# Performance work log

Hardware: AMD Instinct MI355X
Metric: run time of the kernel (lower is better)

## Reference

```python
"""Hybrid interleaved autoregressive decoder trunk of DEPTH layers.

Layer i uses token mixer (i mod 3) alone, followed by a dense squared-ReLU MLP:
  0: stick-breaking attention (sigmoid break probabilities, log-space cumulative sums, strictly causal)
  1: S5 diagonal complex state-space layer (groups of 16 channels share a 64-dim complex state) + GLU
  2: DSA sparse attention: lightweight ReLU token indexer selects top-k causal keys, which are gathered
Every sub-layer: pre-RMSNorm, adaLN shift/scale from the conditioning vector c, gated residual add.

Inputs:  x (BATCH, SEQ, D_MODEL) f32, c (BATCH, D_MODEL) f32, positions (BATCH, SEQ) int32,
         per-layer parameters stacked along a leading layer (or per-mixer-layer) axis.
Output:  (BATCH, SEQ, D_MODEL).
"""
import math
import jax, jax.numpy as jnp
from jax import lax

D_MODEL = 2048
BATCH = 4
SEQ = 4096
DEPTH = 4

N_MIXERS = 3
HEAD_DIM = 128
N_HEADS = D_MODEL // HEAD_DIM
ROPE_THETA = 10000.0
D_FF = 4 * D_MODEL
EPS = 1e-6
SB_Q_BLOCK = 128
S5_GROUP = 16
S5_GROUPS = D_MODEL // S5_GROUP
S5_STATE = 64
S5_CHUNK = 128
S5_DT_MIN = 0.001
S5_DT_MAX = 0.1
IDX_HEADS = 16
IDX_DIM = 64
DSA_TOPK_MAX = 256
DSA_Q_BLOCK = 32
DSA_IN = 3 * D_MODEL + IDX_HEADS * IDX_DIM + IDX_DIM + IDX_HEADS


def rmsnorm(x, g):
    xf = x.astype(jnp.float32)
    y = xf * lax.rsqrt(jnp.mean(xf * xf, axis=-1, keepdims=True) + EPS)
    return (y * g.astype(jnp.float32)).astype(x.dtype)


def rope(x, positions):
    d = x.shape[-1]
    inv_freq = ROPE_THETA ** (-jnp.arange(0, d, 2, dtype=jnp.float32) / d)
    ang = positions.astype(jnp.float32)[..., None] * inv_freq
    cos = jnp.cos(ang)[:, :, None, :]
    sin = jnp.sin(ang)[:, :, None, :]
    xf = x.astype(jnp.float32)
    x1, x2 = xf[..., : d // 2], xf[..., d // 2:]
    return jnp.concatenate([x1 * cos - x2 * sin, x2 * cos + x1 * sin], axis=-1).astype(x.dtype)


def modulate(h, shift, scale):
    return h * (1 + scale[:, None, :]) + shift[:, None, :]


def sq_relu_mlp(h, w1, w2):
    a = jax.nn.relu(h @ w1)
    return (a * a) @ w2


def stick_breaking_mixer(h, w_in, q_gain, k_gain, w_out):
    B, S, _ = h.shape
    q, k, v = jnp.split(h @ w_in, 3, axis=-1)
    q = rmsnorm(q.reshape(B, S, N_HEADS, HEAD_DIM), q_gain)
    k = rmsnorm(k.reshape(B, S, N_HEADS, HEAD_DIM), k_gain)
    v = v.reshape(B, S, N_HEADS, HEAD_DIM)
    nb = S // SB_Q_BLOCK
    qb = q.reshape(B, nb, SB_Q_BLOCK, N_HEADS, HEAD_DIM).transpose(1, 0, 3, 2, 4)
    kpos = jnp.arange(S)
    scale = HEAD_DIM ** -0.5

    def block(args):
        qblk, start = args
        qpos = start + jnp.arange(SB_Q_BLOCK)
        z = jnp.einsum('bhtd,bshd->bhts', qblk, k, preferred_element_type=jnp.float32) * scale
        causal = kpos[None, :] < qpos[:, None]
        log_not = jnp.where(causal, jax.nn.log_sigmoid(-z), 0.0)
        later = lax.cumsum(log_not, axis=3, reverse=True) - log_not
        w = jnp.where(causal, jnp.exp(jax.nn.log_sigmoid(z) + later), 0.0)
        return jnp.einsum('bhts,bshd->bthd', w.astype(v.dtype), v)

    starts = jnp.arange(nb) * SB_Q_BLOCK
    o = lax.map(block, (qb, starts))
    o = o.transpose(1, 0, 2, 3, 4).reshape(B, S, D_MODEL)
    return o @ w_out


def s5_mixer(h, w_in, lam_re, lam_im, log_dt, b_re, b_im, c_re, c_im, d_skip, w_glu):
    B, S, _ = h.shape
    u = h @ w_in
    ug = u.astype(jnp.float32).reshape(B, S, S5_GROUPS, S5_GROUP)
    dt = jnp.exp(log_dt.astype(jnp.float32))[:, None]
    lr = lam_re.astype(jnp.float32)
    li = lam_im.astype(jnp.float32)
    mag = jnp.exp(lr * dt)
    ar = mag * jnp.cos(li * dt)
    ai = mag * jnp.sin(li * dt)
    den = lr * lr + li * li
    fr = ((ar - 1.0) * lr + ai * li) / den
    fi = (ai * lr - (ar - 1.0) * li) / den
    br_ = b_re.astype(jnp.float32)
    bi_ = b_im.astype(jnp.float32)
    bbr = fr[..., None] * br_ - fi[..., None] * bi_
    bbi = fr[..., None] * bi_ + fi[..., None] * br_
    cr = c_re.astype(jnp.float32)
    ci = c_im.astype(jnp.float32)

    def combine(e1, e2):
        a1r, a1i, b1r, b1i = e1
        a2r, a2i, b2r, b2i = e2
        return (a1r * a2r - a1i * a2i, a1r * a2i + a1i * a2r,
                a2r * b1r - a2i * b1i + b2r, a2r * b1i + a2i * b1r + b2i)

    nc = S // S5_CHUNK
    uc = ug.reshape(B, nc, S5_CHUNK, S5_GROUPS, S5_GROUP).transpose(1, 0, 2, 3, 4)

    def chunk_step(carry, u_chunk):
        hr0, hi0 = carry
        bur = jnp.einsum('btgc,gpc->btgp', u_chunk, bbr)
        bui = jnp.einsum('btgc,gpc->btgp', u_chunk, bbi)
        a_r = jnp.broadcast_to(ar, bur.shape)
        a_i = jnp.broadcast_to(ai, bur.shape)
        pr, pi, sr, si = lax.associative_scan(combine, (a_r, a_i, bur, bui), axis=1)
        hr = sr + pr * hr0[:, None] - pi * hi0[:, None]
        hi = si + pr * hi0[:, None] + pi * hr0[:, None]
        y = jnp.einsum('btgp,gcp->btgc', hr, cr) - jnp.einsum('btgp,gcp->btgc', hi, ci)
        return (hr[:, -1], hi[:, -1]), y

    h0 = jnp.zeros((B, S5_GROUPS, S5_STATE), jnp.float32)
    _, ys = lax.scan(chunk_step, (h0, h0), uc)
    y = ys.transpose(1, 0, 2, 3, 4).reshape(B, S, D_MODEL)
    y = y + d_skip.astype(jnp.float32) * u.astype(jnp.float32)
    z = jax.nn.gelu(y).astype(h.dtype)
    a, g = jnp.split(z @ w_glu, 2, axis=-1)
    return a * jax.nn.sigmoid(g)


def dsa_mixer(h, positions, w_in, q_gain, k_gain, w_out):
    B, S, _ = h.shape
    D = D_MODEL
    cuts = [D, 2 * D, 3 * D, 3 * D + IDX_HEADS * IDX_DIM, 3 * D + IDX_HEADS * IDX_DIM + IDX_DIM]
    q, k, v, qi, ki, wi = jnp.split(h @ w_in, cuts, axis=-1)
    q = rope(rmsnorm(q.reshape(B, S, N_HEADS, HEAD_DIM), q_gain), positions)
    k = rope(rmsnorm(k.reshape(B, S, N_HEADS, HEAD_DIM), k_gain), positions)
    v = v.reshape(B, S, N_HEADS, HEAD_DIM)
    qi = rope(qi.reshape(B, S, IDX_HEADS, IDX_DIM), positions)
    ki = rope(ki.reshape(B, S, 1, IDX_DIM), positions)[:, :, 0]
    wi = wi * IDX_HEADS ** -0.5
    topk = min(DSA_TOPK_MAX, S // 4)
    nb = S // DSA_Q_BLOCK
    qb = q.reshape(B, nb, DSA_Q_BLOCK, N_HEADS, HEAD_DIM).transpose(1, 0, 2, 3, 4)
    qib = qi.reshape(B, nb, DSA_Q_BLOCK, IDX_HEADS, IDX_DIM).transpose(1, 0, 2, 3, 4)
    wib = wi.reshape(B, nb, DSA_Q_BLOCK, IDX_HEADS).transpose(1, 0, 2, 3)
    kpos = jnp.arange(S)
    gather = jax.vmap(lambda arr, idx: arr[idx])

    def block(args):
        qblk, qiblk, wiblk, start = args
        qpos = start + jnp.arange(DSA_Q_BLOCK)
        rel = jnp.einsum('bthd,bsd->bths', qiblk, ki, preferred_element_type=jnp.float32) * IDX_DIM ** -0.5
        score = jnp.einsum('bth,bths->bts', wiblk.astype(jnp.float32), jax.nn.relu(rel))
        causal = kpos[None, :] <= qpos[:, None]
        score = jnp.where(causal[None], score, -jnp.inf)
        _, idx = lax.top_k(score, topk)
        valid = idx <= qpos[None, :, None]
        k_sel = gather(k, idx)
        v_sel = gather(v, idx)
        logits = jnp.einsum('bthd,btkhd->bhtk', qblk, k_sel, preferred_element_type=jnp.float32) * HEAD_DIM ** -0.5
        logits = jnp.where(valid[:, None], logits, -jnp.inf)
        p = jax.nn.softmax(logits, axis=-1)
        return jnp.einsum('bhtk,btkhd->bthd', p.astype(v.dtype), v_sel)

    starts = jnp.arange(nb) * DSA_Q_BLOCK
    o = lax.map(block, (qb, qib, wib, starts))
    o = o.transpose(1, 0, 2, 3, 4).reshape(B, S, D_MODEL)
    return o @ w_out


def setup_inputs(seed: int = 0) -> dict:
    key = jax.random.key(seed)
    ks = iter(jax.random.split(key, 32))
    f32 = jnp.float32

    def nrm(shape, scale):
        return jax.random.normal(next(ks), shape, f32) * scale

    D = D_MODEL
    n_sb = len(range(0, DEPTH, N_MIXERS))
    n_s5 = len(range(1, DEPTH, N_MIXERS))
    n_dsa = len(range(2, DEPTH, N_MIXERS))
    G, P, Gc = S5_GROUPS, S5_STATE, S5_GROUP
    x = nrm((BATCH, SEQ, D), 1.0)
    c = nrm((BATCH, D), 1.0)
    positions = jnp.tile(jnp.arange(SEQ, dtype=jnp.int32)[None, :], (BATCH, 1))
    ln1_g = 1.0 + nrm((DEPTH, D), 0.01)
    ln2_g = 1.0 + nrm((DEPTH, D), 0.01)
    ada_w = nrm((DEPTH, D, 6 * D), 0.5 * D ** -0.5)
    ada_b = nrm((DEPTH, 6 * D), 0.02)
    mlp_w1 = nrm((DEPTH, D, D_FF), D ** -0.5)
    mlp_w2 = nrm((DEPTH, D_FF, D), D_FF ** -0.5)
    sb_w_in = nrm((n_sb, D, 3 * D), D ** -0.5)
    sb_q_gain = 1.0 + nrm((n_sb, HEAD_DIM), 0.01)
    sb_k_gain = 1.0 + nrm((n_sb, HEAD_DIM), 0.01)
    sb_w_out = nrm((n_sb, D, D), D ** -0.5)
    s5_w_in = nrm((n_s5, D, D), D ** -0.5)
    s5_lambda_re = -0.5 + nrm((n_s5, G, P), 0.01)
    s5_lambda_im = jnp.pi * jnp.arange(P, dtype=f32)[None, None, :] + nrm((n_s5, G, P), 0.01)
    s5_log_dt = jax.random.uniform(next(ks), (n_s5, G), f32, math.log(S5_DT_MIN), math.log(S5_DT_MAX))
    s5_b_re = nrm((n_s5, G, P, Gc), Gc ** -0.5)
    s5_b_im = nrm((n_s5, G, P, Gc), Gc ** -0.5)
    s5_c_re = nrm((n_s5, G, Gc, P), P ** -0.5)
    s5_c_im = nrm((n_s5, G, Gc, P), P ** -0.5)
    s5_d = nrm((n_s5, D), 1.0)
    s5_w_glu = nrm((n_s5, D, 2 * D), D ** -0.5)
    dsa_w_in = nrm((n_dsa, D, DSA_IN), D ** -0.5)
    dsa_q_gain = 1.0 + nrm((n_dsa, HEAD_DIM), 0.01)
    dsa_k_gain = 1.0 + nrm((n_dsa, HEAD_DIM), 0.01)
    dsa_w_out = nrm((n_dsa, D, D), D ** -0.5)
    return {"x": x, "c": c, "positions": positions,
            "ln1_g": ln1_g, "ln2_g": ln2_g, "ada_w": ada_w, "ada_b": ada_b,
            "mlp_w1": mlp_w1, "mlp_w2": mlp_w2,
            "sb_w_in": sb_w_in, "sb_q_gain": sb_q_gain, "sb_k_gain": sb_k_gain, "sb_w_out": sb_w_out,
            "s5_w_in": s5_w_in, "s5_lambda_re": s5_lambda_re, "s5_lambda_im": s5_lambda_im,
            "s5_log_dt": s5_log_dt, "s5_b_re": s5_b_re, "s5_b_im": s5_b_im,
            "s5_c_re": s5_c_re, "s5_c_im": s5_c_im, "s5_d": s5_d, "s5_w_glu": s5_w_glu,
            "dsa_w_in": dsa_w_in, "dsa_q_gain": dsa_q_gain, "dsa_k_gain": dsa_k_gain, "dsa_w_out": dsa_w_out}


def reference(x, c, positions, ln1_g, ln2_g, ada_w, ada_b, mlp_w1, mlp_w2,
              sb_w_in, sb_q_gain, sb_k_gain, sb_w_out,
              s5_w_in, s5_lambda_re, s5_lambda_im, s5_log_dt, s5_b_re, s5_b_im,
              s5_c_re, s5_c_im, s5_d, s5_w_glu,
              dsa_w_in, dsa_q_gain, dsa_k_gain, dsa_w_out):
    cond = jax.nn.silu(c)
    counts = [0, 0, 0]
    for i in range(DEPTH):
        mod = cond @ ada_w[i] + ada_b[i]
        sh1, sc1, g1, sh2, sc2, g2 = jnp.split(mod, 6, axis=-1)
        h = modulate(rmsnorm(x, ln1_g[i]), sh1, sc1)
        kind = i % N_MIXERS
        j = counts[kind]
        counts[kind] += 1
        if kind == 0:
            y = stick_breaking_mixer(h, sb_w_in[j], sb_q_gain[j], sb_k_gain[j], sb_w_out[j])
        elif kind == 1:
            y = s5_mixer(h, s5_w_in[j], s5_lambda_re[j], s5_lambda_im[j], s5_log_dt[j],
                         s5_b_re[j], s5_b_im[j], s5_c_re[j], s5_c_im[j], s5_d[j], s5_w_glu[j])
        else:
            y = dsa_mixer(h, positions, dsa_w_in[j], dsa_q_gain[j], dsa_k_gain[j], dsa_w_out[j])
        x = x + g1[:, None, :] * y
        h = modulate(rmsnorm(x, ln2_g[i]), sh2, sc2)
        x = x + g2[:, None, :] * sq_relu_mlp(h, mlp_w1[i], mlp_w2[i])
    return x
```

## Files before the change

kernel.hip:

```cpp
#include <hip/hip_runtime.h>
#include <cstdio>
#include <cstdint>
#define WGM_QKV 4
#define WGM_S5U 4
#define WGM_OUT 4
#define WGM_GLU 4
#define WGM_W1 4
#define WGM_W2 4
#define REP_ATT_SB 1
#define REP_ATT_DSA 1
#define SB_STAG false
#define DSA_VARIANT 0
#define REP_LN 1
#define REP_IDX 1
#define REP_SEL 1
#define REP_CARRY 1
#define REP_MLP 1
#define MLP_VARIANT 1
#define REP_W1 1
#define REP_W2 1
#define REP_MOD 1
#define REP_TR 1
#define REP_PRO 1
#define REP_S5PRE 1
#define REP_QKV 1
#define EPI_NULL 0
#define REP_S5A 1
#define REP_S5B 1
#define REP_S5U 1
#define REP_OUT 1
namespace pg8 {
#define PG8_LAS __attribute__((address_space(3)))
typedef unsigned short bf16_t;
typedef short bf16x8 __attribute__((ext_vector_type(8)));
typedef float f32x4 __attribute__((ext_vector_type(4)));
typedef unsigned u32x4 __attribute__((ext_vector_type(4)));
constexpr int BM = 256, BK = 64, HALF = 128, HTB = HALF * BK * 2  , STAGE_BYTES = 8 * HTB, NXCD = 8, WGM = 4;

__host__ __device__ __forceinline__ int lds_byte(int r, int c) { const int st = (r >> 4) * 2 + (c >> 5), rr = r & 15, cc = c & 31, ob = rr * 64 + cc * 2; return st * 1024 + (ob ^ (((ob >> 9) & 1) << 5)); }
__host__ __device__ __forceinline__ void stage_rc(int b, int& R, int& C) { const int st = b / 1024, sb = b % 1024, swz = sb ^ (((sb >> 9) & 1) << 5); R = (st >> 1) * 16 + swz / 64; C = (st & 1) * 32 + (swz % 64) / 2; }
__host__ __device__ __forceinline__ int perm32(int rho) { const int n = rho >> 4, i = rho & 15; return 8 * (i >> 2) + 4 * n + (i & 3); }

struct Unit { int pm, pn; };
struct Gemm { const bf16_t* A; const bf16_t* Bt; int M, N, K; int lda, ldb; };

struct StaticOrder {
    int nM, nN, nwg, G, c, wgm;
    __host__ __device__ void init(int M, int N, int G_, int c_, int wgm_ = WGM) { nM = M / BM; nN = N / BM; nwg = nM * nN; G = G_; c = c_; wgm = wgm_; }
    __host__ __device__ bool next(int i, Unit& u) const {
        const long L = (long)i * G + c; if (L >= nwg) return false;
        int wgid = (int)L; { const int q = nwg / NXCD, r = nwg % NXCD, xcd = wgid % NXCD, off = wgid / NXCD; wgid = (xcd < r ? xcd * (q + 1) : r * (q + 1) + (xcd - r) * q) + off; }
        const int nig = wgm * nN, gid = wgid / nig, fm = gid * wgm, gsz = (nM - fm) < wgm ? (nM - fm) : wgm;
        u.pm = fm + ((wgid % nig) % gsz); u.pn = (wgid % nig) / gsz; return true;
    }
    __device__ __forceinline__ void a_ready(const Unit&) const {}
    __device__ __forceinline__ void done(const Unit&) const {}
};
__device__ __forceinline__ unsigned cvt_pk_bf16(float lo, float hi) { unsigned r; asm volatile("v_cvt_pk_bf16_f32 %0, %1, %2" : "=v"(r) : "v"(lo), "v"(hi)); return r; }
typedef float f32x2 __attribute__((ext_vector_type(2)));
typedef unsigned u32x2 __attribute__((ext_vector_type(2)));
struct EpiF32 {
    static constexpr bool PERM = false, AFTER_DRAIN = false;
    float* C; int ldc;
    __device__ __forceinline__ void operator()(const f32x4 (&acc)[2][2][4][2], const Unit& u, int wr, int wc, int fr, int fq) const {
        const int row0 = u.pm * BM + wr * 64 + fr, col0 = u.pn * BM + wc * 32 + 4 * fq;
#pragma unroll
        for (int ai = 0; ai < 2; ++ai)
#pragma unroll
            for (int m = 0; m < 4; ++m) { float* rowp = C + (size_t)(row0 + ai * HALF + m * 16) * ldc + col0;
#pragma unroll
                for (int bj = 0; bj < 2; ++bj)
#pragma unroll
                    for (int n = 0; n < 2; ++n) *(f32x4*)(rowp + bj * HALF + n * 16) = acc[ai][bj][m][n]; }
    }
};
typedef _Float16 h16x8 __attribute__((ext_vector_type(8)));
typedef _Float16 h16x4 __attribute__((ext_vector_type(4)));
struct EpiRes {
    static constexpr bool PERM = true, AFTER_DRAIN = false;
    const void* base; void* out; const float* gate; int gpitch; int in_f32, out_f32;
    __device__ __forceinline__ void operator()(const f32x4 (&acc)[2][2][4][2], const Unit& u, int wr, int wc, int fr, int fq) const {
        const int row0 = u.pm * BM + wr * 64 + fr, col0 = u.pn * BM + wc * 32 + 8 * fq;
        const float* gp = gate + (size_t)(u.pm >> 4) * gpitch + col0;
        f32x4 gv[2][2];
#pragma unroll
        for (int bj = 0; bj < 2; ++bj)
#pragma unroll
            for (int n = 0; n < 2; ++n) gv[bj][n] = *(const f32x4*)(gp + bj * HALF + n * 4);
#pragma unroll
        for (int ai = 0; ai < 2; ++ai)
#pragma unroll
            for (int m = 0; m < 4; ++m) { const size_t off = (size_t)(row0 + ai * HALF + m * 16) * 2048 + col0;
#pragma unroll
                for (int bj = 0; bj < 2; ++bj) { f32x4 b0, b1;
                    if (in_f32) { b0 = *(const f32x4*)((const float*)base + off + bj * HALF); b1 = *(const f32x4*)((const float*)base + off + bj * HALF + 4); }
                    else { const h16x8 hv = *(const h16x8*)((const _Float16*)base + off + bj * HALF);
                        b0 = (f32x4){(float)hv[0], (float)hv[1], (float)hv[2], (float)hv[3]}; b1 = (f32x4){(float)hv[4], (float)hv[5], (float)hv[6], (float)hv[7]}; }
                    const f32x4 r0 = b0 + gv[bj][0] * acc[ai][bj][m][0], r1 = b1 + gv[bj][1] * acc[ai][bj][m][1];
                    if (out_f32) { *(f32x4*)((float*)out + off + bj * HALF) = r0; *(f32x4*)((float*)out + off + bj * HALF + 4) = r1; }
                    else { h16x8 o; o[0] = (_Float16)r0[0]; o[1] = (_Float16)r0[1]; o[2] = (_Float16)r0[2]; o[3] = (_Float16)r0[3]; o[4] = (_Float16)r1[0]; o[5] = (_Float16)r1[1]; o[6] = (_Float16)r1[2]; o[7] = (_Float16)r1[3];
                        *(h16x8*)((_Float16*)out + off + bj * HALF) = o; } }
                if (m == 3) asm volatile("" ::: "memory"); }
    }
};
struct EpiRelu2 {
    static constexpr bool PERM = true, AFTER_DRAIN = false;
    bf16_t* O; int ldc; int skip = 0;
    __device__ __forceinline__ void operator()(const f32x4 (&acc)[2][2][4][2], const Unit& u, int wr, int wc, int fr, int fq) const {
        if (skip) return;
        const int row0 = u.pm * BM + wr * 64 + fr, col0 = u.pn * BM + wc * 32 + 8 * fq;
#pragma unroll
        for (int ai = 0; ai < 2; ++ai)
#pragma unroll
            for (int m = 0; m < 4; ++m) { bf16_t* rowp = O + (size_t)(row0 + ai * HALF + m * 16) * ldc + col0;
#pragma unroll
                for (int bj = 0; bj < 2; ++bj) { f32x4 v0 = acc[ai][bj][m][0], v1 = acc[ai][bj][m][1];
#pragma unroll
                    for (int j = 0; j < 4; ++j) { const float a = fmaxf(v0[j], 0.f), b = fmaxf(v1[j], 0.f); v0[j] = a * a; v1[j] = b * b; }
                    u32x4 w; w.x = cvt_pk_bf16(v0[0], v0[1]); w.y = cvt_pk_bf16(v0[2], v0[3]); w.z = cvt_pk_bf16(v1[0], v1[1]); w.w = cvt_pk_bf16(v1[2], v1[3]);
                    *(u32x4*)(rowp + bj * HALF) = w; } }
    }
};
struct EpiBf16Plain {
    static constexpr bool PERM = true, AFTER_DRAIN = false;
    bf16_t* O; int ldc;
    __device__ __forceinline__ void operator()(const f32x4 (&acc)[2][2][4][2], const Unit& u, int wr, int wc, int fr, int fq) const {
        const int row0 = u.pm * BM + wr * 64 + fr, col0 = u.pn * BM + wc * 32 + 8 * fq;
#pragma unroll
        for (int ai = 0; ai < 2; ++ai)
#pragma unroll
            for (int m = 0; m < 4; ++m) { bf16_t* rowp = O + (size_t)(row0 + ai * HALF + m * 16) * ldc + col0;
#pragma unroll
                for (int bj = 0; bj < 2; ++bj) { const f32x4 v0 = acc[ai][bj][m][0], v1 = acc[ai][bj][m][1];
                    u32x4 w; w.x = cvt_pk_bf16(v0[0], v0[1]); w.y = cvt_pk_bf16(v0[2], v0[3]); w.z = cvt_pk_bf16(v1[0], v1[1]); w.w = cvt_pk_bf16(v1[2], v1[3]);
                    *(u32x4*)(rowp + bj * HALF) = w; } }
    }
};
struct EpiGluRes {
    static constexpr bool PERM = false, AFTER_DRAIN = false;
    const _Float16* base; _Float16* out; const float* gate; int gpitch;
    __device__ __forceinline__ void operator()(const f32x4 (&acc)[2][2][4][2], const Unit& u, int wr, int wc, int fr, int fq) const {
        const int row0 = u.pm * BM + wr * 64 + fr, col0 = u.pn * HALF + wc * 32 + 4 * fq;
        const float* gp = gate + (size_t)(u.pm >> 4) * gpitch + col0;
        f32x4 gv[2];
#pragma unroll
        for (int n = 0; n < 2; ++n) gv[n] = *(const f32x4*)(gp + n * 16);
#pragma unroll
        for (int ai = 0; ai < 2; ++ai)
#pragma unroll
            for (int m = 0; m < 4; ++m) { const size_t off = (size_t)(row0 + ai * HALF + m * 16) * 2048 + col0;
#pragma unroll
                for (int n = 0; n < 2; ++n) { const h16x4 hv = *(const h16x4*)(base + off + n * 16); const f32x4 bs = {(float)hv[0], (float)hv[1], (float)hv[2], (float)hv[3]};
                    const f32x4 a = acc[ai][0][m][n], g = acc[ai][1][m][n]; f32x4 y;
#pragma unroll
                    for (int j = 0; j < 4; ++j) y[j] = a[j] * __builtin_amdgcn_rcpf(1.0f + __builtin_amdgcn_exp2f(-1.4426950408889634f * g[j]));
                    const f32x4 r = bs + gv[n] * y; h16x4 o; o[0] = (_Float16)r[0]; o[1] = (_Float16)r[1]; o[2] = (_Float16)r[2]; o[3] = (_Float16)r[3];
                    *(h16x4*)(out + off + n * 16) = o; }
                if (m == 3) asm volatile("" ::: "memory"); }
    }
};
struct GroupOrder {
    int G, c;
    __device__ __forceinline__ bool next(int i, Unit& u) const { const int L = i * G + c; if (L >= 512) return false; u.pm = L; u.pn = L >> 2; return true; }
    __device__ __forceinline__ void a_ready(const Unit&) const {}
    __device__ __forceinline__ void done(const Unit&) const {}
};
struct EpiS5U {
    static constexpr bool PERM = true, AFTER_DRAIN = false;
    bf16_t* AG;
    __device__ __forceinline__ void operator()(const f32x4 (&acc)[2][2][4][2], const Unit& u, int wr, int wc, int fr, int fq) const {
        const int row0 = u.pm * BM + wr * 64 + fr, col0 = u.pn * BM + wc * 32 + 8 * fq;
#pragma unroll
        for (int ai = 0; ai < 2; ++ai)
#pragma unroll
            for (int m = 0; m < 4; ++m) { const int row = row0 + ai * HALF + m * 16, rb = (row >> 12) * 256 + ((row & 4095) >> 4), tl = row & 15;
#pragma unroll
                for (int bj = 0; bj < 2; ++bj) { const int col = col0 + bj * HALF, g = col >> 4, c0 = col & 15; const f32x4 v0 = acc[ai][bj][m][0], v1 = acc[ai][bj][m][1];
                    u32x4 w; w.x = cvt_pk_bf16(v0[0], v0[1]); w.y = cvt_pk_bf16(v0[2], v0[3]); w.z = cvt_pk_bf16(v1[0], v1[1]); w.w = cvt_pk_bf16(v1[2], v1[3]);
                    *(u32x4*)(AG + ((size_t)(g * 1024 + rb) * 384 + tl * 16 + c0)) = w; } }
    }
};
struct EpiS5E {
    static constexpr bool PERM = false, AFTER_DRAIN = false;
    float* E;
    __device__ __forceinline__ void operator()(const f32x4 (&acc)[2][2][4][2], const Unit& u, int wr, int wc, int fr, int fq) const {
        const int row0 = u.pm * BM + wr * 64 + fr, col0 = wc * 32 + 4 * fq;
#pragma unroll
        for (int ai = 0; ai < 2; ++ai)
#pragma unroll
            for (int m = 0; m < 4; ++m) { float* rowp = E + (size_t)(row0 + ai * HALF + m * 16) * 128 + col0;
#pragma unroll
                for (int n = 0; n < 2; ++n) *(f32x4*)(rowp + n * 16) = acc[ai][0][m][n]; }
    }
};
struct EpiS5Out {
    static constexpr bool PERM = true, AFTER_DRAIN = false;
    __amdgpu_buffer_rsrc_t rAG, rZG, rD;
    __device__ __forceinline__ void operator()(const f32x4 (&acc)[2][2][4][2], const Unit& u, int wr, int wc, int, int) const {
        int ln; asm volatile("v_mbcnt_lo_u32_b32 %0, -1, 0\n\tv_mbcnt_hi_u32_b32 %0, -1, %0" : "=v"(ln));
        const int fr = ln & 15, fq = ln >> 4;
        const int col0 = wc * 32 + 8 * fq;
        const unsigned rowb = (unsigned)(u.pm * BM + wr * 64 + fr);
        const unsigned dof = (unsigned)(u.pn * 16 + 8 * (fq & 1)) * 4u;
        const f32x4 d0 = __builtin_bit_cast(f32x4, __builtin_amdgcn_raw_buffer_load_b128(rD, dof, 0, 0)), d1 = __builtin_bit_cast(f32x4, __builtin_amdgcn_raw_buffer_load_b128(rD, dof + 16u, 0, 0));
#pragma unroll
        for (int ai = 0; ai < 2; ++ai)
#pragma unroll
            for (int m = 0; m < 4; ++m) { const unsigned row = rowb + (unsigned)(ai * HALF + m * 16);
#pragma unroll
                for (int bj = 0; bj < 2; ++bj) { const int n0 = col0 + bj * HALF;
                    const u32x4 uv = __builtin_bit_cast(u32x4, __builtin_amdgcn_raw_buffer_load_b128(rAG, (row * 384u + (unsigned)n0) * 2u, 0, 0));
                    const unsigned ux = uv[0], uy = uv[1], uz = uv[2], uw = uv[3];
                    f32x4 y0 = acc[ai][bj][m][0], y1 = acc[ai][bj][m][1];
                    y0[0] += d0[0] * __builtin_bit_cast(float, ux << 16); y0[1] += d0[1] * __builtin_bit_cast(float, ux & 0xffff0000u);
                    y0[2] += d0[2] * __builtin_bit_cast(float, uy << 16); y0[3] += d0[3] * __builtin_bit_cast(float, uy & 0xffff0000u);
                    y1[0] += d1[0] * __builtin_bit_cast(float, uz << 16); y1[1] += d1[1] * __builtin_bit_cast(float, uz & 0xffff0000u);
                    y1[2] += d1[2] * __builtin_bit_cast(float, uw << 16); y1[3] += d1[3] * __builtin_bit_cast(float, uw & 0xffff0000u);
#pragma unroll
                    for (int j = 0; j < 4; ++j) {
                        { const float y = y0[j], a2 = 1.5957691216057308f * (y + 0.044715f * y * y * y); y0[j] = y * __builtin_amdgcn_rcpf(1.0f + __builtin_amdgcn_exp2f(-1.4426950408889634f * a2)); }
                        { const float y = y1[j], a2 = 1.5957691216057308f * (y + 0.044715f * y * y * y); y1[j] = y * __builtin_amdgcn_rcpf(1.0f + __builtin_amdgcn_exp2f(-1.4426950408889634f * a2)); } }
                    u32x4 w; w.x = cvt_pk_bf16(y0[0], y0[1]); w.y = cvt_pk_bf16(y0[2], y0[3]); w.z = cvt_pk_bf16(y1[0], y1[1]); w.w = cvt_pk_bf16(y1[2], y1[3]);
                    __builtin_amdgcn_raw_buffer_store_b128(w, rZG, (row * 256u + (unsigned)n0) * 2u, 0, 0); } }
    }
};
struct EpiQkv {
    static constexpr bool PERM = false, AFTER_DRAIN = false;
    bf16_t* QN; bf16_t* KN; bf16_t* VN; bf16_t* QI; bf16_t* KI; float* WI;
    const float* gq; const float* gk; const float* CS; const float* CS2; int dsa; float QS, eps;
    PG8_LAS float* P;
    int skip = 0;
    __device__ __forceinline__ static unsigned long long pk4(const f32x4 v) { return (unsigned long long)cvt_pk_bf16(v[0], v[1]) | ((unsigned long long)cvt_pk_bf16(v[2], v[3]) << 32); }
    __device__ __forceinline__ void operator()(const f32x4 (&acc)[2][2][4][2], const Unit& u, int wr, int wc, int fr, int fq) const {
        if (skip) return;
        const int row0 = u.pm * BM + wr * 64 + fr, lrow0 = wr * 64 + fr, sec = u.pn >> 3;
        if (sec < 2) {
            const int xidx = ((fr + 16 * fq) ^ 32) << 2;
#pragma unroll
            for (int ai = 0; ai < 2; ++ai)
#pragma unroll
                for (int m = 0; m < 4; ++m)
#pragma unroll
                    for (int bj = 0; bj < 2; ++bj) { const f32x4 a = acc[ai][bj][m][0], b = acc[ai][bj][m][1];
                        float ss = ((a[0] * a[0] + a[1] * a[1]) + (a[2] * a[2] + a[3] * a[3])) + ((b[0] * b[0] + b[1] * b[1]) + (b[2] * b[2] + b[3] * b[3]));
                        ss += __builtin_bit_cast(float, (unsigned)__builtin_amdgcn_ds_swizzle(__builtin_bit_cast(int, ss), (16 << 10) | 0x1F));
                        ss += __builtin_bit_cast(float, __builtin_amdgcn_ds_bpermute(xidx, __builtin_bit_cast(int, ss)));
                        if (fq == 0) P[((ai * HALF + lrow0 + m * 16) * 2 + bj) * 4 + wc] = ss; }
            asm volatile("s_waitcnt lgkmcnt(0)" ::: "memory"); __builtin_amdgcn_s_barrier(); asm volatile("" ::: "memory");
            int d0 = 16 * wc + 4 * fq; asm volatile("" : "+v"(d0));
            const float* gp = sec ? gk : gq;
            const f32x4 g0 = *(const f32x4*)(gp + d0), g1 = *(const f32x4*)(gp + 64 + d0);
            const f32x4 h0 = *(const f32x4*)(gp + 2 * d0), h1 = *(const f32x4*)(gp + 2 * d0 + 4);
            bf16_t* dst = (sec ? KN : QN) + (size_t)(u.pn & 7) * 256 + d0; const float qs = sec ? 1.0f : QS;
#pragma unroll
            for (int ai = 0; ai < 2; ++ai)
#pragma unroll
                for (int m = 0; m < 4; ++m) { const int lrow = ai * HALF + lrow0 + m * 16; const size_t row = (size_t)(row0 + ai * HALF + m * 16);
                    if (dsa) {
                        const f32x4 cs = *(const f32x4*)(CS + row * 128 + d0), sn = *(const f32x4*)(CS + row * 128 + 64 + d0);
#pragma unroll
                        for (int bj = 0; bj < 2; ++bj) { const f32x4 pp = *(const PG8_LAS f32x4*)(P + (lrow * 2 + bj) * 4);
                            const float r = qs * __builtin_amdgcn_rsqf(((pp[0] + pp[1]) + (pp[2] + pp[3])) * (1.0f / 128.0f) + eps);
                            const f32x4 y0 = acc[ai][bj][m][0] * r * g0, y1 = acc[ai][bj][m][1] * r * g1;
                            const f32x4 o0 = y0 * cs - y1 * sn, o1 = y1 * cs + y0 * sn;
                            bf16_t* dp = dst + row * 2048 + bj * 128;
                            *(unsigned long long*)dp = pk4(o0); *(unsigned long long*)(dp + 64) = pk4(o1); }
                    } else {
#pragma unroll
                        for (int bj = 0; bj < 2; ++bj) { const f32x4 pp = *(const PG8_LAS f32x4*)(P + (lrow * 2 + bj) * 4);
                            const float r = qs * __builtin_amdgcn_rsqf(((pp[0] + pp[1]) + (pp[2] + pp[3])) * (1.0f / 128.0f) + eps);
                            const f32x4 y0 = acc[ai][bj][m][0] * r * h0, y1 = acc[ai][bj][m][1] * r * h1;
                            u32x4 w; w.x = cvt_pk_bf16(y0[0], y0[1]); w.y = cvt_pk_bf16(y0[2], y0[3]); w.z = cvt_pk_bf16(y1[0], y1[1]); w.w = cvt_pk_bf16(y1[2], y1[3]);
                            *(u32x4*)(dst + d0 + row * 2048 + bj * 128) = w; }
                    } }
        } else if (sec == 2) {
            bf16_t* dst = VN + (size_t)(u.pn & 7) * 256 + 32 * wc + 8 * fq;
#pragma unroll
            for (int ai = 0; ai < 2; ++ai)
#pragma unroll
                for (int m = 0; m < 4; ++m) { const size_t row = (size_t)(row0 + ai * HALF + m * 16);
#pragma unroll
                    for (int bj = 0; bj < 2; ++bj) { const f32x4 v0 = acc[ai][bj][m][0], v1 = acc[ai][bj][m][1];
                        u32x4 w; w.x = cvt_pk_bf16(v0[0], v0[1]); w.y = cvt_pk_bf16(v0[2], v0[3]); w.z = cvt_pk_bf16(v1[0], v1[1]); w.w = cvt_pk_bf16(v1[2], v1[3]);
                        *(u32x4*)(dst + row * 2048 + bj * 128) = w; } }
        } else if (u.pn < 28) {
            const int d0 = 16 * (wc & 1) + 4 * fq;
#pragma unroll
            for (int ai = 0; ai < 2; ++ai)
#pragma unroll
                for (int m = 0; m < 4; ++m) { const size_t row = (size_t)(row0 + ai * HALF + m * 16);
                    const f32x4 cs = *(const f32x4*)(CS2 + row * 64 + d0), sn = *(const f32x4*)(CS2 + row * 64 + 32 + d0);
#pragma unroll
                    for (int bj = 0; bj < 2; ++bj) { const f32x4 y0 = acc[ai][bj][m][0], y1 = acc[ai][bj][m][1];
                        const f32x4 o0 = y0 * cs - y1 * sn, o1 = y1 * cs + y0 * sn;
                        bf16_t* dp = QI + row * 1024 + (size_t)((2 * (u.pn - 24) + bj) * 2 + (wc >> 1)) * 64 + d0;
                        *(unsigned long long*)dp = pk4(o0); *(unsigned long long*)(dp + 32) = pk4(o1); } }
        } else {
            const int d0 = 16 * (wc & 1) + 4 * fq;
#pragma unroll
            for (int ai = 0; ai < 2; ++ai)
#pragma unroll
                for (int m = 0; m < 4; ++m) { const size_t row = (size_t)(row0 + ai * HALF + m * 16);
                    if (wc < 2) { const f32x4 cs = *(const f32x4*)(CS2 + row * 64 + d0), sn = *(const f32x4*)(CS2 + row * 64 + 32 + d0);
                        const f32x4 y0 = acc[ai][0][m][0], y1 = acc[ai][0][m][1]; const f32x4 o0 = y0 * cs - y1 * sn, o1 = y1 * cs + y0 * sn;
                        bf16_t* dp = KI + row * 64 + d0; *(unsigned long long*)dp = pk4(o0); *(unsigned long long*)(dp + 32) = pk4(o1); }
                    else if (wc == 2) *(f32x4*)(WI + row * 16 + 4 * fq) = acc[ai][0][m][0] * (0.25f * 0.125f); }
        }
    }
};
template <class Epi, class Sched, bool ALIGN_EPI = false, bool SP2 = false, bool AGRP = false  >
__device__ __forceinline__ void gemm_phase(PG8_LAS unsigned char* lds, const Gemm g, const Sched& S, const Epi& E, int wid_in  ) {
    int lane_; asm volatile("v_mbcnt_lo_u32_b32 %0, -1, 0\n\tv_mbcnt_hi_u32_b32 %0, -1, %0" : "=v"(lane_));
    const int wid = wid_in, tid = wid * 64 + lane_, lane = lane_, wr = wid >> 2, wc = wid & 3, fr = lane & 15, fq = lane >> 4;
    const int K = g.K, nt = K / BK, lda = g.lda ? g.lda : K, ldb = g.ldb ? g.ldb : K;
    unsigned voffA[2], voffB[2];
#pragma unroll
    for (int i = 0; i < 2; ++i) { int R, C; stage_rc(tid * 16 + i * 8192, R, C); const int Rb = Epi::PERM ? ((R & ~31) + perm32(R & 31)) : R;
        voffA[i] = AGRP ? (unsigned)((C >> 4) * (g.M * 16) + R * 16 + (C & 15)) * 2u : (unsigned)(R * lda + C) * 2u; voffB[i] = (unsigned)(Rb * ldb + C) * 2u; }
    const size_t kstepA = AGRP ? (size_t)4 * g.M * 16 * 2 : (size_t)(BK * 2), kstepB = (size_t)(BK * 2);
    const size_t hstepA = AGRP ? (size_t)HALF * 16 * 2 : (size_t)HALF * lda * 2, hstepB = (size_t)HALF * ldb * 2;
    const size_t tstepA = 2 * hstepA, tstepB = 2 * hstepB;
    const unsigned ldsw = (unsigned)wid * 1024u;
    const int aoff = lds_byte(wr * 64 + fr, fq * 8), boff = lds_byte(wc * 32 + fr, fq * 8);
#define PG8_SA(b, h) (((b) * 2 + (h)) * HTB)
#define PG8_SB(b, h) ((4 + (b) * 2 + (h)) * HTB)
#define PG8_STAGE(bufoff, gbase, voff) do { _Pragma("unroll") for (int _i = 0; _i < 2; ++_i) \
        __builtin_amdgcn_global_load_lds((const unsigned*)((const char*)(gbase) + (voff)[_i]), (PG8_LAS unsigned*)(lds + (bufoff) + ldsw + _i * 8192), 16, 0, 0); } while (0)
#define PG8_LDA(dst, b, h) do { _Pragma("unroll") for (int m = 0; m < 4; ++m) _Pragma("unroll") for (int k = 0; k < 2; ++k) dst[m][k] = *(const PG8_LAS bf16x8*)(lds + PG8_SA(b, h) + aoff + m * 2048 + k * 1024); } while (0)
#define PG8_LDB(dst, b, h) do { _Pragma("unroll") for (int n = 0; n < 2; ++n) _Pragma("unroll") for (int k = 0; k < 2; ++k) dst[n][k] = *(const PG8_LAS bf16x8*)(lds + PG8_SB(b, h) + boff + n * 2048 + k * 1024); } while (0)
#define PG8_MMA(ai, bj, At, Bt) do { __builtin_amdgcn_s_setprio(1); _Pragma("unroll") for (int m = 0; m < 4; ++m) _Pragma("unroll") for (int n = 0; n < 2; ++n) _Pragma("unroll") for (int k = 0; k < 2; ++k) \
        acc[ai][bj][m][n] = __builtin_amdgcn_mfma_f32_16x16x32_bf16(Bt[n][k], At[m][k], acc[ai][bj][m][n], 0, 0, 0); __builtin_amdgcn_s_setprio(0); } while (0)
#define PG8_WAIT_V(n) asm volatile("s_waitcnt vmcnt(" #n ")" ::: "memory")
#define PG8_WAIT_L(n) asm volatile("s_waitcnt lgkmcnt(" #n ")" ::: "memory")
#define PG8_BAR __builtin_amdgcn_s_barrier()
#define PG8_SCHED __builtin_amdgcn_sched_barrier(0)
    Unit cur, nxt; int ui = 0;
    if (!S.next(0, cur)) return;
    f32x4 acc[2][2][4][2];
#pragma unroll
    for (int a = 0; a < 2; ++a)
#pragma unroll
        for (int b = 0; b < 2; ++b)
#pragma unroll
            for (int m = 0; m < 4; ++m)
#pragma unroll
                for (int n = 0; n < 2; ++n) acc[a][b][m][n] = (f32x4){0.f, 0.f, 0.f, 0.f};
    bf16x8 At[4][2], B0[2][2], B1[2][2];
    const char* cA = (const char*)g.A + (size_t)cur.pm * tstepA; const char* cB = (const char*)g.Bt + (size_t)cur.pn * tstepB;
    S.a_ready(cur);
    if constexpr (SP2) {
        PG8_STAGE(PG8_SB(0, 0), cB, voffB); PG8_STAGE(PG8_SB(0, 1), cB + hstepB, voffB); PG8_STAGE(PG8_SA(0, 0), cA, voffA); PG8_STAGE(PG8_SA(0, 1), cA + hstepA, voffA);
        if (wr == 1) PG8_BAR;
        PG8_WAIT_V(2); PG8_BAR;
        PG8_STAGE(PG8_SB(1, 0), cB + kstepB, voffB); PG8_STAGE(PG8_SA(1, 0), cA + kstepA, voffA); PG8_STAGE(PG8_SB(1, 1), cB + hstepB + kstepB, voffB);
        PG8_WAIT_V(6); PG8_BAR;
    } else {
        PG8_STAGE(PG8_SB(0, 0), cB, voffB); PG8_STAGE(PG8_SA(0, 0), cA, voffA); PG8_STAGE(PG8_SB(0, 1), cB + hstepB, voffB); PG8_STAGE(PG8_SA(0, 1), cA + hstepA, voffA);
        if (wr == 1) PG8_BAR;
        PG8_WAIT_V(4); PG8_BAR;
        PG8_STAGE(PG8_SB(1, 0), cB + kstepB, voffB); PG8_STAGE(PG8_SA(1, 0), cA + kstepA, voffA); PG8_STAGE(PG8_SB(1, 1), cB + hstepB + kstepB, voffB);
        PG8_WAIT_V(6); PG8_BAR;
    }
    for (;;) {
        const bool has_next = S.next(ui + 1, nxt);
        const char* nA = has_next ? (const char*)g.A + (size_t)nxt.pm * tstepA : cA; const char* nB = has_next ? (const char*)g.Bt + (size_t)nxt.pn * tstepB : cB;
        for (int t = 0; t < nt; t += 2) {
            const bool last = (t == nt - 2);
            const char* a1 = cA + (size_t)(t + 1) * kstepA;
            const char* a2 = last ? nA : cA + (size_t)(t + 2) * kstepA; const char* b2 = last ? nB : cB + (size_t)(t + 2) * kstepB;
            const char* a3 = a2 + kstepA; const char* b3 = b2 + kstepB;
            if (last && has_next) S.a_ready(nxt);
            if constexpr (SP2) {
            PG8_LDB(B0, 0, 0); PG8_LDB(B1, 0, 1); PG8_SCHED; PG8_LDA(At, 0, 0); PG8_STAGE(PG8_SA(1, 1), a1 + hstepA, voffA);
            PG8_WAIT_V(8); PG8_WAIT_L(0); PG8_BAR; PG8_MMA(0, 0, At, B0); PG8_MMA(0, 1, At, B1); PG8_BAR; PG8_SCHED;
            PG8_LDA(At, 0, 1); PG8_STAGE(PG8_SB(0, 0), b2, voffB); PG8_STAGE(PG8_SB(0, 1), b2 + hstepB, voffB); PG8_STAGE(PG8_SA(0, 0), a2, voffA);
            PG8_WAIT_V(8); PG8_WAIT_L(0); PG8_BAR; PG8_MMA(1, 0, At, B0); PG8_MMA(1, 1, At, B1); PG8_BAR; PG8_SCHED;
            PG8_LDB(B0, 1, 0); PG8_LDB(B1, 1, 1); PG8_SCHED; PG8_LDA(At, 1, 0); PG8_STAGE(PG8_SA(0, 1), a2 + hstepA, voffA);
            PG8_WAIT_V(8); PG8_WAIT_L(0); PG8_BAR; PG8_MMA(0, 0, At, B0); PG8_MMA(0, 1, At, B1); PG8_BAR; PG8_SCHED;
            PG8_LDA(At, 1, 1); PG8_STAGE(PG8_SB(1, 0), b3, voffB); PG8_STAGE(PG8_SB(1, 1), b3 + hstepB, voffB); PG8_STAGE(PG8_SA(1, 0), a3, voffA);
            PG8_WAIT_V(8); PG8_WAIT_L(0); PG8_BAR; PG8_MMA(1, 0, At, B0); PG8_MMA(1, 1, At, B1); PG8_BAR; PG8_SCHED;
            } else {
            PG8_LDB(B0, 0, 0); PG8_SCHED; PG8_LDA(At, 0, 0); PG8_STAGE(PG8_SA(1, 1), a1 + hstepA, voffA);
            PG8_WAIT_L(8); PG8_BAR; PG8_WAIT_L(0); PG8_MMA(0, 0, At, B0); PG8_BAR; PG8_SCHED;
            PG8_LDB(B1, 0, 1); PG8_STAGE(PG8_SB(0, 0), b2, voffB);
            PG8_BAR; PG8_WAIT_L(0); PG8_MMA(0, 1, At, B1); PG8_BAR;
            PG8_LDA(At, 0, 1); PG8_STAGE(PG8_SA(0, 0), a2, voffA);
            PG8_BAR; PG8_WAIT_L(0); PG8_MMA(1, 0, At, B0); PG8_BAR; PG8_SCHED;
            PG8_STAGE(PG8_SB(0, 1), b2 + hstepB, voffB);
            PG8_WAIT_V(6); PG8_BAR; PG8_MMA(1, 1, At, B1); PG8_BAR;
            PG8_LDB(B0, 1, 0); PG8_SCHED; PG8_LDA(At, 1, 0); PG8_STAGE(PG8_SA(0, 1), a2 + hstepA, voffA);
            PG8_WAIT_L(8); PG8_BAR; PG8_WAIT_L(0); PG8_MMA(0, 0, At, B0); PG8_BAR; PG8_SCHED;
            PG8_LDB(B1, 1, 1); PG8_STAGE(PG8_SB(1, 0), b3, voffB);
            PG8_BAR; PG8_WAIT_L(0); PG8_MMA(0, 1, At, B1); PG8_BAR;
            PG8_LDA(At, 1, 1); PG8_STAGE(PG8_SA(1, 0), a3, voffA);
            PG8_BAR; PG8_WAIT_L(0); PG8_MMA(1, 0, At, B0); PG8_BAR; PG8_SCHED;
            PG8_STAGE(PG8_SB(1, 1), b3 + hstepB, voffB);
            PG8_WAIT_V(6); PG8_BAR; PG8_MMA(1, 1, At, B1); PG8_BAR;
            }
        }
        if constexpr (ALIGN_EPI) { if (wr == 0) PG8_BAR; }
        if constexpr (!Epi::AFTER_DRAIN) { E(acc, cur, wr, wc, fr, fq); S.done(cur); }
        if (!has_next) break;
#pragma unroll
        for (int a = 0; a < 2; ++a)
#pragma unroll
            for (int b = 0; b < 2; ++b)
#pragma unroll
                for (int m = 0; m < 4; ++m)
#pragma unroll
                    for (int n = 0; n < 2; ++n) acc[a][b][m][n] = (f32x4){0.f, 0.f, 0.f, 0.f};
        cur = nxt; cA = nA; cB = nB; ++ui;
        if constexpr (ALIGN_EPI) { if (wr == 1) PG8_BAR; }
    }
    PG8_WAIT_V(0);
    if constexpr (!ALIGN_EPI) { if (wr == 0) PG8_BAR; }
    PG8_BAR;
    if constexpr (Epi::AFTER_DRAIN) { E.fused(acc, cur, wr, wc, fr, fq, lds, wid, lane); S.done(cur); }
#undef PG8_SA
#undef PG8_SB
#undef PG8_STAGE
#undef PG8_LDA
#undef PG8_LDB
#undef PG8_MMA
#undef PG8_WAIT_V
#undef PG8_WAIT_L
#undef PG8_BAR
#undef PG8_SCHED
}
}
constexpr int NB = 4, S = 4096, D = 2048, M = NB * S, FF = 8192, NH = 16, HD = 128, NL = 4;
constexpr int G5 = 128, P5 = 64, C5 = 16;
constexpr int DSA_N = 7248, DSA_NP = 7424, TOPK = 256;
constexpr float EPS = 1e-6f;
constexpr float QSCALE = 0.08838834764831845f * 1.4426950408889634f;
constexpr int NWAVES = 8;

constexpr size_t MiB = 1u << 20;
constexpr size_t WS_CTL = 0, CTL_ZERO_BYTES = 1 * MiB;
constexpr size_t WS_MOD = 2 * MiB;
constexpr size_t WS_S5C = 3 * MiB;
constexpr size_t WS_W1T = 8 * MiB;
constexpr size_t WS_W2T = WS_W1T + 128 * MiB;
constexpr size_t WS_SBIN = WS_W2T + 128 * MiB;
constexpr size_t WS_SBOUT = WS_SBIN + 48 * MiB;
constexpr size_t WS_S5IN = WS_SBOUT + 16 * MiB;
constexpr size_t WS_S5GLU = WS_S5IN + 8 * MiB;
constexpr size_t WS_DSAIN = WS_S5GLU + 16 * MiB;
constexpr size_t WS_DSAOUT = WS_DSAIN + 29 * MiB;
constexpr size_t WS_H = WS_DSAOUT + 8 * MiB + 3 * MiB;
constexpr size_t WS_BIG = WS_H + 64 * MiB;
constexpr size_t WS_QN = WS_BIG + 464 * MiB, WS_KN = WS_QN + 64 * MiB, WS_VN = WS_KN + 64 * MiB, WS_O = WS_VN + 64 * MiB;
constexpr size_t WS_QI = WS_O + 64 * MiB;
constexpr size_t WS_CS = WS_QI + 32 * MiB, WS_CS2 = WS_QI + 40 * MiB;
constexpr size_t WS_KI = WS_QI + 64 * MiB;
constexpr size_t WS_WI = WS_KI + 4 * MiB;
constexpr size_t WS_BITS = WS_WI + 1 * MiB;
constexpr size_t WS_B1 = WS_BITS + 8 * MiB;
constexpr size_t WS_B3 = WS_B1 + 16 * MiB;
constexpr size_t WS_END = WS_B3 + 24 * MiB;
constexpr size_t WS_AG = WS_BIG;
constexpr size_t WS_XH = WS_BIG + 384 * MiB;
constexpr size_t WS_E = WS_BIG + 96 * MiB;
static_assert((size_t)DSA_NP * D * 2 == 29 * MiB && (size_t)M * DSA_NP * 4 == 464 * MiB, "ws map");
constexpr int CW_TMO = 0, CW_BAR = 4096;

constexpr int RING_OFF = 0, RING_BYTES = 131072;
constexpr int LDSCTL_OFF = RING_BYTES, MISC_OFF = LDSCTL_OFF + 320;
constexpr int EPI_OFF = RING_BYTES + 512;
constexpr int LDS_BYTES = 147456;

#define GAS __attribute__((address_space(1)))
#define LAS __attribute__((address_space(3)))
typedef unsigned short bf16;
typedef unsigned v4u __attribute__((ext_vector_type(4)));
typedef unsigned v2u __attribute__((ext_vector_type(2)));
typedef float f32x4 __attribute__((ext_vector_type(4)));
typedef float f32x2v __attribute__((ext_vector_type(2)));
#define LDS_WAIT() asm volatile("s_waitcnt lgkmcnt(0)" ::: "memory")
#define VM_WAIT() asm volatile("s_waitcnt vmcnt(0)" ::: "memory")
__device__ __forceinline__ unsigned f2bf(float f) { unsigned u = __builtin_bit_cast(unsigned, f); return (u + 0x7fffu + ((u >> 16) & 1u)) >> 16; }
__device__ __forceinline__ unsigned pk2(float lo, float hi) { return f2bf(lo) | (f2bf(hi) << 16); }
__device__ __forceinline__ float bflo(unsigned u) { return __builtin_bit_cast(float, u << 16); }
__device__ __forceinline__ float bfhi(unsigned u) { return __builtin_bit_cast(float, u & 0xffff0000u); }
#define XB_TMO      128
#define XB_XCNT(j)  (256  + 64 * (j))
#define XB_XSUB(j)  (1280 + 64 * (j))
#define XB_XGEN(j)  (2304 + 64 * (j))
#define XB_TOP      3328
#define XB_TOPGEN   3392
#define XCD_BAR_WORDS 3456
#define XB_SPIN_CAP (1u << 18)

__device__ __forceinline__ unsigned xb_ld(unsigned* p)              { return __hip_atomic_load(p, __ATOMIC_RELAXED, __HIP_MEMORY_SCOPE_AGENT); }
__device__ __forceinline__ unsigned xb_add(unsigned* p, unsigned v) { return __hip_atomic_fetch_add(p, v, __ATOMIC_RELAXED, __HIP_MEMORY_SCOPE_AGENT); }
__device__ __forceinline__ unsigned xb_xcc_id() { return (unsigned)__builtin_amdgcn_s_getreg((3 << 11) | 20) & 0xFu; }
#define XB_SPIN(cond, bar) do { unsigned _sp = 0; while (cond) { __builtin_amdgcn_s_sleep(1); \
    if ((++_sp & 255u) == 0u) { if (xb_ld(&(bar)[XB_TMO])) break; if (_sp > XB_SPIN_CAP) { atomicAdd(&(bar)[XB_TMO], 1u); break; } } } } while (0)

struct XcdBarrier {
    unsigned* bar; unsigned x;
    volatile LAS unsigned* st;
};

__device__ __forceinline__ XcdBarrier xcd_barrier_post(unsigned* bar, volatile LAS unsigned* st) {
    XcdBarrier b; b.bar = bar; b.x = xb_xcc_id(); b.st = st;
    if (threadIdx.x == 0) (void)xb_add(&bar[XB_XCNT(b.x)], 1u);
    return b;
}
__device__ __forceinline__ void xcd_barrier_complete(unsigned* bar, unsigned x, unsigned& nloc, unsigned& nx) {
    const unsigned G = gridDim.x * gridDim.y * gridDim.z;
    unsigned sum, cnt, mine, sp = 0u;
    for (;;) {
        sum = 0u; cnt = 0u; mine = 0u;
#pragma unroll
        for (unsigned j = 0; j < 16; ++j) { const unsigned c = xb_ld(&bar[XB_XCNT(j)]); sum += c; cnt += (c > 0u) ? 1u : 0u; mine = (j == x) ? c : mine; }
        if (sum == G) break;
        __builtin_amdgcn_s_sleep(1);
        if ((++sp & 255u) == 0u) { if (xb_ld(&bar[XB_TMO])) break; if (sp > XB_SPIN_CAP) { atomicAdd(&bar[XB_TMO], 1u); break; } }
    }
    nloc = mine > 0u ? mine : 1u; nx = cnt > 0u ? cnt : 1u;
}

__device__ __forceinline__ void xcd_barrier(const XcdBarrier& b, const bool is_t0  ) {
    asm volatile("s_waitcnt vmcnt(0)" ::: "memory");
    __syncthreads();
    if (is_t0) {
        unsigned* bar = b.bar;
        __builtin_amdgcn_s_waitcnt(0);
        unsigned nloc = b.st[0], nx = b.st[1];
        if (nloc == 0u) { xcd_barrier_complete(bar, b.x, nloc, nx); b.st[0] = nloc; b.st[1] = nx; }
        const unsigned old = xb_add(&bar[XB_XSUB(b.x)], 1u);
        const unsigned gen = old / nloc;
        if (old + 1u == (gen + 1u) * nloc) {
            __builtin_amdgcn_fence(__ATOMIC_RELEASE, "agent");
            asm volatile("s_waitcnt vmcnt(0)" ::: "memory");
            const unsigned og = xb_add(&bar[XB_TOP], 1u);
            const unsigned tg = og / nx;
            if (og + 1u == (tg + 1u) * nx) xb_add(&bar[XB_TOPGEN], 1u);
            else XB_SPIN(xb_ld(&bar[XB_TOPGEN]) == tg, bar);
            __builtin_amdgcn_fence(__ATOMIC_ACQUIRE, "agent");
            xb_add(&bar[XB_XGEN(b.x)], 1u);
            asm volatile("s_waitcnt vmcnt(0)" ::: "memory");
        } else {
            XB_SPIN(xb_ld(&bar[XB_XGEN(b.x)]) == gen, bar);
            __builtin_amdgcn_fence(__ATOMIC_ACQUIRE, "agent");
            asm volatile("s_waitcnt vmcnt(0)" ::: "memory");
        }
    }
    __syncthreads();
}
struct U2 { unsigned lo, up; };
__device__ __forceinline__ U2 swap_self(unsigned v) {
    unsigned w = v; asm volatile("" : "+v"(w));
    auto rr = __builtin_amdgcn_permlane32_swap(v, w, false, false); U2 r; r.lo = rr[0]; r.up = rr[1]; return r;
}
__device__ __forceinline__ float swap_add(float v) { const U2 r = swap_self(__builtin_bit_cast(unsigned, v)); return __builtin_bit_cast(float, r.lo) + __builtin_bit_cast(float, r.up); }
__device__ __forceinline__ float swap_max(float v) { const U2 r = swap_self(__builtin_bit_cast(unsigned, v)); return fmaxf(__builtin_bit_cast(float, r.lo), __builtin_bit_cast(float, r.up)); }
template <int O> __device__ __forceinline__ unsigned xor_u(unsigned v) {
    if constexpr (O == 1) return (unsigned)__builtin_amdgcn_update_dpp(0, (int)v, 0xB1, 0xF, 0xF, true);
    else if constexpr (O == 2) return (unsigned)__builtin_amdgcn_update_dpp(0, (int)v, 0x4E, 0xF, 0xF, true);
    else return (unsigned)__builtin_amdgcn_ds_swizzle((int)v, (O << 10) | 0x1F);
}
template <int O> __device__ __forceinline__ float xor_f(float v) { return __builtin_bit_cast(float, xor_u<O>(__builtin_bit_cast(unsigned, v))); }
__device__ __forceinline__ float half_sum32(float v) {
    v += xor_f<1>(v); v += xor_f<2>(v); v += xor_f<4>(v); v += xor_f<8>(v); v += xor_f<16>(v); return v;
}
__device__ __forceinline__ float wave_sum(float v) {
    return swap_add(half_sum32(v));
}
__device__ __forceinline__ float wave_max(float v) {
    v = fmaxf(v, xor_f<1>(v)); v = fmaxf(v, xor_f<2>(v)); v = fmaxf(v, xor_f<4>(v)); v = fmaxf(v, xor_f<8>(v)); v = fmaxf(v, xor_f<16>(v));
    return swap_max(v);
}
__device__ __forceinline__ int wave_sum_i(int v) {
    v += (int)xor_u<1>((unsigned)v); v += (int)xor_u<2>((unsigned)v); v += (int)xor_u<4>((unsigned)v); v += (int)xor_u<8>((unsigned)v); v += (int)xor_u<16>((unsigned)v);
    const U2 r = swap_self((unsigned)v); return (int)(r.lo + r.up);
}
__device__ __forceinline__ float dot4(f32x4 a, f32x4 b) { return (a.x * b.x + a.y * b.y) + (a.z * b.z + a.w * b.w); }

struct Ctx { int tid, lane, wave, G, vcu, gw, NGW; LAS unsigned char* lds; };
__device__ __forceinline__ Ctx fresh(const Ctx& X) {
    Ctx Y = X; int l; asm volatile("v_mbcnt_lo_u32_b32 %0, -1, 0\n\tv_mbcnt_hi_u32_b32 %0, -1, %0" : "=v"(l));
    asm volatile("" : "+s"(Y.wave), "+s"(Y.vcu), "+s"(Y.G));
    Y.lane = l; Y.tid = Y.wave * 64 + l; Y.gw = Y.vcu * NWAVES + Y.wave; Y.NGW = Y.G * NWAVES; return Y;
}

enum { TR_ID = 0, TR_GLU = 1, TR_QKV = 2, TR_DSA = 3 };
__device__ __forceinline__ int tr_src(int r, int mode, int Nsrc) {
    if (mode == TR_ID) return r < Nsrc ? r : -1;
    if (mode == TR_GLU) return ((r >> 7) & 1) * 2048 + (r >> 8) * 128 + (r & 127);
    const int q = r & 127, wc = q >> 5, n = (q >> 4) & 1, f4 = q & 15;
    if (r < 4096 && mode == TR_DSA) return (r & ~127) + 16 * wc + f4 + 64 * n;
    if (r < 6144) return (r & ~127) + 32 * wc + 2 * (f4 & 12) + 4 * n + (f4 & 3);
    if (mode == TR_QKV) return -1;
    if (r < 7168) return (r & ~127) + 64 * (wc >> 1) + 16 * (wc & 1) + f4 + 32 * n;
    if (r < 7168 + 128) { if (wc < 2) return 7168 + 16 * wc + f4 + 32 * n; if (wc == 2 && n == 0) return 7232 + f4; }
    return -1;
}
__device__ __forceinline__ void tr_item(const float* W, int K, int Nsrc, bf16* WT, int mode, int item, int nblk, int lane, LAS unsigned char* stg) {
    const int kb = item / nblk, nb = item - kb * nblk, k0 = 64 * kb, r0 = 128 * nb + 2 * lane, sc4 = tr_src(r0 & ~3, mode, Nsrc), sc = sc4 < 0 ? -1 : sc4 + (r0 & 3);
    f32x2v v[64];
    if (sc >= 0) { const float* src = W + (size_t)k0 * Nsrc + sc;
#pragma unroll
        for (int i = 0; i < 64; ++i) v[i] = *(const f32x2v*)(src + (size_t)i * Nsrc); }
    else {
#pragma unroll
        for (int i = 0; i < 64; ++i) v[i] = (f32x2v){0.f, 0.f}; }
#pragma unroll
    for (int j = 0; j < 2; ++j) {
#pragma unroll
        for (int q = 0; q < 8; ++q) { v4u o; o.x = pg8::cvt_pk_bf16(v[8 * q][j], v[8 * q + 1][j]); o.y = pg8::cvt_pk_bf16(v[8 * q + 2][j], v[8 * q + 3][j]); o.z = pg8::cvt_pk_bf16(v[8 * q + 4][j], v[8 * q + 5][j]); o.w = pg8::cvt_pk_bf16(v[8 * q + 6][j], v[8 * q + 7][j]);
            const int slot = ((((q ^ (lane & 7)) << 1) | j) ^ ((lane >> 3) & 1));
            *(LAS v4u*)(stg + lane * 256 + slot * 16) = o; } }
    LDS_WAIT();
    bf16* dst = WT + (size_t)(128 * nb + (lane >> 3)) * K + k0 + 8 * (lane & 7);
#pragma unroll
    for (int s2 = 0; s2 < 16; ++s2) { const int n = 8 * s2 + (lane >> 3), pp = n >> 1, q = lane & 7;
        const int slot = ((((q ^ (pp & 7)) << 1) | (n & 1)) ^ ((pp >> 3) & 1));
        const v4u o = *(LAS v4u*)(stg + pp * 256 + slot * 16);
        *(v4u*)(dst + (size_t)(8 * s2) * K) = o; }
    LDS_WAIT();
}
__device__ __forceinline__ void tr_matrix(const Ctx& X, const float* W, int K, int Nsrc, int Ndst, bf16* WT, int mode, int& rot, int gw, int ngw) {
    const int nblk = Ndst / 128, nitems = (K / 64) * nblk;
    int first = gw - rot; if (first < 0) first += ngw;
    for (int it = first; it < nitems; it += ngw) tr_item(W, K, Nsrc, WT, mode, it, nblk, X.lane, X.lds + RING_OFF + X.wave * 16384);
    rot = (rot + nitems) % ngw;
}
__device__ __forceinline__ void ph_rope_tables(const Ctx& X, const int* positions, float* CS, float* CS2) {
    for (int idx = X.gw * 64 + X.lane; idx < M * 96; idx += X.NGW * 64) {
        const int m = idx / 96, i = idx - m * 96; const float pos = (float)positions[m];
        if (i < 64) { const float a = pos * exp2f(-(float)i * (13.287712379549449f / 64.0f)); CS[(size_t)m * 128 + i] = cosf(a); CS[(size_t)m * 128 + 64 + i] = sinf(a); }
        else { const int i2 = i - 64; const float a = pos * exp2f(-(float)i2 * (13.287712379549449f / 32.0f)); CS2[(size_t)m * 64 + i2] = cosf(a); CS2[(size_t)m * 64 + 32 + i2] = sinf(a); }
    }
}
__device__ __forceinline__ void ph_mod(const Ctx& X, const float* cin, const float* ada_w, const float* ada_b, float* MOD) {
    LAS float* condl = (LAS float*)(X.lds + RING_OFF);
    LAS float* red = (LAS float*)(X.lds + RING_OFF + 32768);
    for (int i = X.tid; i < NB * D; i += 512) { const float c = cin[i]; condl[i] = c / (1.0f + __expf(-c)); }
    __syncthreads();
    for (int it = (int)((blockIdx.x + X.G - 64 % X.G) % X.G); it < NL * 48; it += X.G) {
        const int l = it / 48, n0 = (it % 48) * 256;
        const float* W = ada_w + (size_t)l * D * (6 * D) + n0 + 4 * X.lane;
        f32x4 a0 = {0.f, 0.f, 0.f, 0.f}, a1 = a0, a2 = a0, a3 = a0;
#pragma unroll 8
        for (int kk = 0; kk < 256; ++kk) { const int k = X.wave * 256 + kk; const f32x4 w = *(const f32x4*)(W + (size_t)k * (6 * D));
            a0 += condl[k] * w; a1 += condl[2048 + k] * w; a2 += condl[4096 + k] * w; a3 += condl[6144 + k] * w; }
        *(LAS f32x4*)(red + (X.wave * 4 + 0) * 256 + 4 * X.lane) = a0; *(LAS f32x4*)(red + (X.wave * 4 + 1) * 256 + 4 * X.lane) = a1;
        *(LAS f32x4*)(red + (X.wave * 4 + 2) * 256 + 4 * X.lane) = a2; *(LAS f32x4*)(red + (X.wave * 4 + 3) * 256 + 4 * X.lane) = a3;
        __syncthreads();
        for (int o = X.tid; o < 1024; o += 512) { const int b = o >> 8, c = o & 255; float s = 0.f;
#pragma unroll
            for (int w = 0; w < 8; ++w) s += red[(w * 4 + b) * 256 + c];
            MOD[(size_t)(l * NB + b) * (6 * D) + n0 + c] = s + ada_b[(size_t)l * (6 * D) + n0 + c]; }
        __syncthreads();
    }
}
__device__ __forceinline__ void ph_ln_mod(const Ctx& X, const float* x, const float* lng, const float* modl, int sh_off, int sc_off, bf16* H) {
    const int lane = X.lane;
    for (int b = 0; b < NB; ++b) {
        if (X.gw >= S) break;
        const float* mb = modl + (size_t)b * (6 * D);
        f32x4 ga[8], sh[8];
#pragma unroll
        for (int j = 0; j < 8; ++j) { const int col = 4 * lane + 256 * j; ga[j] = *(const f32x4*)(lng + col) * (1.0f + *(const f32x4*)(mb + sc_off + col)); sh[j] = *(const f32x4*)(mb + sh_off + col); }
        f32x4 vn[8];
        { const f32x4* xr = (const f32x4*)(x + ((size_t)b * S + X.gw) * D) + lane;
#pragma unroll
          for (int j = 0; j < 8; ++j) vn[j] = xr[64 * j]; }
        for (int t = X.gw; t < S; t += X.NGW) {
            f32x4 v[8];
#pragma unroll
            for (int j = 0; j < 8; ++j) v[j] = vn[j];
            if (t + X.NGW < S) { const f32x4* xr = (const f32x4*)(x + ((size_t)b * S + t + X.NGW) * D) + lane;
#pragma unroll
                for (int j = 0; j < 8; ++j) vn[j] = xr[64 * j]; }
            float ss = 0.f;
#pragma unroll
            for (int j = 0; j < 8; ++j) ss += dot4(v[j], v[j]);
            ss = wave_sum(ss);
            const float r = 1.0f / sqrtf(ss * (1.0f / D) + EPS);
            bf16* hrow = H + ((size_t)b * S + t) * D + 4 * lane;
#pragma unroll
            for (int j = 0; j < 8; ++j) { const f32x4 y = v[j] * r * ga[j] + sh[j];
                v2u o; o.x = pk2(y.x, y.y); o.y = pk2(y.z, y.w);
                *(v2u*)(hrow + 256 * j) = o; }
        }
    }
}
typedef _Float16 h16x8 __attribute__((ext_vector_type(8)));
__device__ __forceinline__ void ph_ln_mod_h(const Ctx& X, const _Float16* x, const float* lng, const float* modl, int sh_off, int sc_off, bf16* H) {
    const int lane = X.lane;
    for (int b = 0; b < NB; ++b) {
        if (X.gw >= S) break;
        const float* mb = modl + (size_t)b * (6 * D);
        f32x4 ga[8], sh[8];
#pragma unroll
        for (int j = 0; j < 8; ++j) { const int col = 8 * lane + 512 * (j >> 1) + 4 * (j & 1); ga[j] = *(const f32x4*)(lng + col) * (1.0f + *(const f32x4*)(mb + sc_off + col)); sh[j] = *(const f32x4*)(mb + sh_off + col); }
        h16x8 vn[4];
        { const h16x8* xr = (const h16x8*)(x + ((size_t)b * S + X.gw) * D) + lane;
#pragma unroll
          for (int j = 0; j < 4; ++j) vn[j] = xr[64 * j]; }
        for (int t = X.gw; t < S; t += X.NGW) {
            f32x4 v[8];
#pragma unroll
            for (int j = 0; j < 4; ++j) { v[2 * j] = (f32x4){(float)vn[j][0], (float)vn[j][1], (float)vn[j][2], (float)vn[j][3]}; v[2 * j + 1] = (f32x4){(float)vn[j][4], (float)vn[j][5], (float)vn[j][6], (float)vn[j][7]}; }
            if (t + X.NGW < S) { const h16x8* xr = (const h16x8*)(x + ((size_t)b * S + t + X.NGW) * D) + lane;
#pragma unroll
                for (int j = 0; j < 4; ++j) vn[j] = xr[64 * j]; }
            float ss = 0.f;
#pragma unroll
            for (int j = 0; j < 8; ++j) ss += dot4(v[j], v[j]);
            ss = wave_sum(ss);
            const float r = 1.0f / sqrtf(ss * (1.0f / D) + EPS);
            bf16* hrow = H + ((size_t)b * S + t) * D + 8 * lane;
#pragma unroll
            for (int j = 0; j < 4; ++j) { const f32x4 y0 = v[2 * j] * r * ga[2 * j] + sh[2 * j], y1 = v[2 * j + 1] * r * ga[2 * j + 1] + sh[2 * j + 1];
                v4u o; o.x = pk2(y0.x, y0.y); o.y = pk2(y0.z, y0.w); o.z = pk2(y1.x, y1.y); o.w = pk2(y1.z, y1.w);
                *(v4u*)(hrow + 512 * j) = o; }
        }
    }
}
#define SEL_WRLANE(w, v, LN) asm("s_nop 1\n\tv_writelane_b32 %0, %1, %2" : "+v"(w) : "s"(v), "i"(LN))
template <int NG8>
__device__ __forceinline__ void sel_row(int lane, int t, __amdgpu_buffer_rsrc_t rS, unsigned row_off, unsigned* bw) {
    constexpr int NR = 8 * NG8, J0 = NR - 8;
    unsigned key[NR];
    const unsigned lane4 = (unsigned)lane * 4u;
#pragma unroll
    for (int j = 0; j < J0; ++j) key[j] = __builtin_amdgcn_raw_buffer_load_b32(rS, lane4, row_off + 256u * j, 0);
#pragma unroll
    for (int j = J0; j < NR; ++j) { const int d4 = 4 * (t - 64 * j); int v4 = (int)lane4 < d4 ? (int)lane4 : d4; v4 = v4 > 0 ? v4 : 0;
        key[j] = __builtin_amdgcn_raw_buffer_load_b32(rS, (unsigned)v4, row_off + 256u * j, 0); }
    asm volatile("" ::: "memory");
#pragma unroll
    for (int j = 0; j < NR; ++j) { const unsigned u = key[j]; const unsigned img = u ^ ((unsigned)((int)u >> 31) | 0x80000000u);
        key[j] = (j < J0 || lane <= t - 64 * j) ? img : 0u; }
    unsigned T = 0u; bool exact = false;
#pragma unroll 1
    for (int bit = 31; bit >= 0; --bit) { const unsigned cand = T | (1u << bit); int cnt = 0;
#pragma unroll
        for (int g8 = 0; g8 < NG8; ++g8) { unsigned long long m0, m1, m2, m3, m4, m5, m6, m7;
            asm volatile("v_cmp_ge_u32_e64 %0, %8, %16\n\tv_cmp_ge_u32_e64 %1, %9, %16\n\tv_cmp_ge_u32_e64 %2, %10, %16\n\tv_cmp_ge_u32_e64 %3, %11, %16\n\t"
                         "v_cmp_ge_u32_e64 %4, %12, %16\n\tv_cmp_ge_u32_e64 %5, %13, %16\n\tv_cmp_ge_u32_e64 %6, %14, %16\n\tv_cmp_ge_u32_e64 %7, %15, %16"
                         : "=s"(m0), "=s"(m1), "=s"(m2), "=s"(m3), "=s"(m4), "=s"(m5), "=s"(m6), "=s"(m7)
                         : "v"(key[g8 * 8]), "v"(key[g8 * 8 + 1]), "v"(key[g8 * 8 + 2]), "v"(key[g8 * 8 + 3]), "v"(key[g8 * 8 + 4]), "v"(key[g8 * 8 + 5]), "v"(key[g8 * 8 + 6]), "v"(key[g8 * 8 + 7]), "v"(cand));
            cnt += (__popcll(m0) + __popcll(m1)) + (__popcll(m2) + __popcll(m3)) + (__popcll(m4) + __popcll(m5)) + (__popcll(m6) + __popcll(m7)); }
        if (cnt >= TOPK) T = cand;
        if (cnt == TOPK) { exact = true; break; } }
    unsigned w0 = 0u, w1 = 0u;
    if (exact) {
#pragma unroll
        for (int j = 0; j < NR; ++j) { const unsigned long long ms = __ballot(key[j] >= T);
            { const unsigned mlo = (unsigned)ms, mhi = (unsigned)(ms >> 32);
            if (j < 32) { SEL_WRLANE(w0, mlo, (2 * j) & 63); SEL_WRLANE(w0, mhi, (2 * j + 1) & 63); }
            else { SEL_WRLANE(w1, mlo, (2 * j) & 63); SEL_WRLANE(w1, mhi, (2 * j + 1) & 63); } } }
    } else {
        int cgt = 0;
#pragma unroll
        for (int j = 0; j < NR; ++j) cgt += __popcll(__ballot(key[j] > T));
        const int need = TOPK - cgt; int run = 0;
#pragma unroll
        for (int j = 0; j < NR; ++j) { const bool gt = key[j] > T, eq = key[j] == T;
            const unsigned long long meq = __ballot(eq);
            const int rank = run + (int)__builtin_amdgcn_mbcnt_hi((unsigned)(meq >> 32), __builtin_amdgcn_mbcnt_lo((unsigned)meq, 0u));
            const bool sel = gt || (eq && rank < need); run += __popcll(meq);
            const unsigned long long ms = __ballot(sel);
            { const unsigned mlo = (unsigned)ms, mhi = (unsigned)(ms >> 32);
            if (j < 32) { SEL_WRLANE(w0, mlo, (2 * j) & 63); SEL_WRLANE(w0, mhi, (2 * j + 1) & 63); }
            else { SEL_WRLANE(w1, mlo, (2 * j) & 63); SEL_WRLANE(w1, mhi, (2 * j + 1) & 63); } } }
    }
    bw[lane] = w0; bw[64 + lane] = w1;
}
__device__ __forceinline__ void ph_idx_scores(const Ctx& X, const bf16* QI, const bf16* KI, const float* WI, float* SC, unsigned* BITS) {
    typedef short bf16x8 __attribute__((ext_vector_type(8)));
    typedef float f32x16 __attribute__((ext_vector_type(16)));
    const int tid = X.tid, lane = X.lane, wid = X.wave, r32 = lane & 31, hi = lane >> 5;
    LAS char* lds = (LAS char*)(X.lds + RING_OFF);
    const __amdgpu_buffer_rsrc_t rK = __builtin_amdgcn_make_buffer_rsrc((void*)KI, (short)0, M * 64 * 2, 0x00020000);
    const __amdgpu_buffer_rsrc_t rQ = __builtin_amdgcn_make_buffer_rsrc((void*)QI, (short)0, M * 1024 * 2, 0x00020000);
    const __amdgpu_buffer_rsrc_t rS = __builtin_amdgcn_make_buffer_rsrc((void*)SC, (short)0, 0x40000000, 0x00020000);
    unsigned st_g[4], st_l[4];
#pragma unroll
    for (int j = 0; j < 4; ++j) { const int p = tid + 512 * j, key = p >> 3, pc = p & 7; st_g[j] = (unsigned)p * 16u; st_l[j] = (unsigned)(key * 128 + ((pc ^ ((key >> 1) & 7)) << 4)); }
    unsigned rd[4];
#pragma unroll
    for (int d0 = 0; d0 < 4; ++d0) rd[d0] = (unsigned)(r32 * 128 + (((2 * d0 + hi) ^ ((r32 >> 1) & 7)) << 4));
    const int qsel = (r32 >> 2) & 1, hsel = (r32 & 3) + 4 * (r32 >> 3);
    for (int slot = X.vcu; slot < 256; slot += X.G) {
        for (int b = 0; b < NB; ++b) {
            const int blk = (b & 1) ? 255 - slot : slot;
            const int t0 = blk * 16, m0 = b * S + t0, tq = t0 + 2 * wid;
            const int nch = (t0 + 15) / 256 + 1;
            bf16x8 afr[4];
#pragma unroll
            for (int d0 = 0; d0 < 4; ++d0) afr[d0] = __builtin_bit_cast(bf16x8, __builtin_amdgcn_raw_buffer_load_b128(rQ, (unsigned)((2 * wid + qsel) * 1024 + hsel * 64 + d0 * 16 + hi * 8) * 2u, (unsigned)m0 * 2048u, 0));
            float wv[16];
#pragma unroll
            for (int q = 0; q < 4; ++q) { const f32x4 w4 = *(const f32x4*)(WI + (size_t)(m0 + 2 * wid + hi) * 16 + 4 * q);
                wv[4 * q] = w4.x; wv[4 * q + 1] = w4.y; wv[4 * q + 2] = w4.z; wv[4 * q + 3] = w4.w; }
            v4u st[4];
            __syncthreads();
#pragma unroll
            for (int j = 0; j < 4; ++j) st[j] = __builtin_amdgcn_raw_buffer_load_b128(rK, st_g[j], (unsigned)(b * S) * 128u, 0);
#pragma unroll
            for (int j = 0; j < 4; ++j) *(LAS v4u*)(lds + st_l[j]) = st[j];
            __syncthreads();
            for (int c = 0; c < nch; ++c) {
                const int kb = c * 256, buf = c & 1; const bool more = c + 1 < nch;
                if (more) {
#pragma unroll
                    for (int j = 0; j < 4; ++j) st[j] = __builtin_amdgcn_raw_buffer_load_b128(rK, st_g[j], (unsigned)(b * S + kb + 256) * 128u, 0); }
                const LAS char* cb = lds + buf * 32768;
                const unsigned srow = (unsigned)(m0 + 2 * wid) * (unsigned)(S * 4) + (unsigned)kb * 4u;
                const int ngrp = ((tq + 1 - kb) >> 5) + 1;
#define IDX_LOADB(GP, B0, B1) _Pragma("unroll") for (int d0 = 0; d0 < 4; ++d0) { B0[d0] = *(const LAS bf16x8*)(cb + (2 * (GP)) * 4096 + rd[d0]); B1[d0] = *(const LAS bf16x8*)(cb + (2 * (GP) + 1) * 4096 + rd[d0]); }
#define IDX_MMA(B0, B1, A0, A1) _Pragma("unroll") for (int d0 = 0; d0 < 4; ++d0) { A0 = __builtin_amdgcn_mfma_f32_32x32x16_bf16(afr[d0], B0[d0], A0, 0, 0, 0); A1 = __builtin_amdgcn_mfma_f32_32x32x16_bf16(afr[d0], B1[d0], A1, 0, 0, 0); }
#define IDX_FIN(ACC, GRP) do { typedef int i32x16 __attribute__((ext_vector_type(16))); \
                    const f32x16 rl_ = __builtin_bit_cast(f32x16, __builtin_elementwise_max(__builtin_bit_cast(i32x16, ACC), (i32x16)(0)));     \
                    float s0_ = 0.f, s1_ = 0.f; _Pragma("unroll") for (int r = 0; r < 16; r += 2) { s0_ = __builtin_fmaf(wv[r], rl_[r], s0_); s1_ = __builtin_fmaf(wv[r + 1], rl_[r + 1], s1_); } \
                    __builtin_amdgcn_raw_buffer_store_b32(__builtin_bit_cast(unsigned, s0_ + s1_), rS, (unsigned)(hi * (S * 4) + ((GRP) * 32 + r32) * 4), srow, 0); } while (0)
                if (ngrp >= 8) {
                    bf16x8 bA[4], bB[4]; f32x16 pa0 = {}, pa1 = {};
                    IDX_LOADB(0, bA, bB); IDX_MMA(bA, bB, pa0, pa1);
#pragma unroll
                    for (int gp = 0; gp < 4; ++gp) {
                        f32x16 na0 = {}, na1 = {};
                        if (gp < 3) { IDX_LOADB(gp + 1, bA, bB); IDX_MMA(bA, bB, na0, na1); }
                        IDX_FIN(pa0, 2 * gp); IDX_FIN(pa1, 2 * gp + 1);
                        pa0 = na0; pa1 = na1;
                    }
                } else {
#pragma unroll
                    for (int gp = 0; gp < 4; ++gp) {
                        if (2 * gp < ngrp) {
                            bf16x8 bA[4], bB[4]; f32x16 pa0 = {}, pa1 = {};
                            IDX_LOADB(gp, bA, bB); IDX_MMA(bA, bB, pa0, pa1);
                            IDX_FIN(pa0, 2 * gp); IDX_FIN(pa1, 2 * gp + 1);
                        }
                    }
                }
#undef IDX_LOADB
#undef IDX_MMA
#undef IDX_FIN
                if (more) {
#pragma unroll
                    for (int j = 0; j < 4; ++j) *(LAS v4u*)(lds + (buf ^ 1) * 32768 + st_l[j]) = st[j]; }
                __syncthreads();
            }
            asm volatile("s_waitcnt vmcnt(0)" ::: "memory");
#pragma unroll 1
            for (int r = 0; r < 2; ++r) {
                const int t = tq + r, m = m0 + 2 * wid + r;
                unsigned* bw = BITS + (size_t)m * 128;
                if (t < TOPK) {
#pragma unroll
                    for (int q = 0; q < 2; ++q) { const int w = lane + 64 * q, lo = 32 * w; bw[w] = (t >= lo + 31) ? 0xffffffffu : (t < lo ? 0u : ((2u << (t - lo)) - 1u)); }
                    continue;
                }
                const unsigned row_off = (unsigned)m * (unsigned)(S * 4);
                switch (t >> 9) {
                    case 0: sel_row<1>(lane, t, rS, row_off, bw); break;
                    case 1: sel_row<2>(lane, t, rS, row_off, bw); break;
                    case 2: sel_row<3>(lane, t, rS, row_off, bw); break;
                    case 3: sel_row<4>(lane, t, rS, row_off, bw); break;
                    case 4: sel_row<5>(lane, t, rS, row_off, bw); break;
                    case 5: sel_row<6>(lane, t, rS, row_off, bw); break;
                    case 6: sel_row<7>(lane, t, rS, row_off, bw); break;
                    default: sel_row<8>(lane, t, rS, row_off, bw); break;
                }
            }
        }
    }
}
__device__ __forceinline__ void ph_s5_pre(const Ctx& X, const float* lre, const float* lim, const float* logdt, const float* bre, const float* bim, const float* cre, const float* cim,
                                          float* S5C, bf16* B1, bf16* B3) {
    LAS float* APr = (LAS float*)(X.lds + RING_OFF);
    LAS float* APi = APr + 17 * 64;
    LAS float* BBr = APi + 17 * 64;
    LAS float* BBi = BBr + 1024;
    LAS float* CR = BBi + 1024;
    LAS float* CI = CR + 1024;
    LAS float* KT = CI + 1024;
    float* AT16R = S5C; float* AT16I = S5C + G5 * P5;
    for (int w2 = blockIdx.x; 2 * w2 < G5; w2 += X.G) for (int e2 = 0; e2 < 2; ++e2) {
        const int g = 2 * w2 + e2;
        __syncthreads();
        if (X.tid < 64) { const int p = X.tid, gp = g * 64 + p;
            const float dt = expf(logdt[g]), lr = lre[gp], li = lim[gp];
            const float mag = expf(lr * dt), ang = li * dt, ar = mag * cosf(ang), ai = mag * sinf(ang);
            const float den = lr * lr + li * li;
            const float fr = ((ar - 1.0f) * lr + ai * li) / den, fi = (ai * lr - (ar - 1.0f) * li) / den;
            float pr = 1.0f, pi = 0.0f;
            for (int tau = 0; tau <= 16; ++tau) { APr[tau * 64 + p] = pr; APi[tau * 64 + p] = pi; const float nr = pr * ar - pi * ai, ni = pr * ai + pi * ar; pr = nr; pi = ni; }
            AT16R[gp] = APr[16 * 64 + p]; AT16I[gp] = APi[16 * 64 + p];
            for (int c = 0; c < C5; ++c) { const float br = bre[(size_t)gp * C5 + c], bi = bim[(size_t)gp * C5 + c]; BBr[p * 16 + c] = fr * br - fi * bi; BBi[p * 16 + c] = fr * bi + fi * br; } }
        for (int i = X.tid; i < 1024; i += 512) { CR[i] = cre[(size_t)g * 1024 + i]; CI[i] = cim[(size_t)g * 1024 + i]; }
        __syncthreads();
        for (int o = X.tid; o < 4096; o += 512) { const int tau = o >> 8, c = (o >> 4) & 15, cp = o & 15; float sacc = 0.f;
            for (int p = 0; p < 64; ++p) { const float ar_ = APr[tau * 64 + p], ai_ = APi[tau * 64 + p], br_ = BBr[p * 16 + cp], bi_ = BBi[p * 16 + cp];
                sacc += CR[c * 64 + p] * (ar_ * br_ - ai_ * bi_) - CI[c * 64 + p] * (ar_ * bi_ + ai_ * br_); }
            KT[o] = sacc; }
        __syncthreads();
        bf16* b3 = B3 + (size_t)g * 256 * 384;
        for (int idx = X.tid; idx < 256 * 192; idx += 512) { const int n = idx / 192, kp = idx - n * 192, t = n >> 4, c = n & 15; float v[2];
#pragma unroll
            for (int e = 0; e < 2; ++e) { const int k = 2 * kp + e;
                if (k < 256) { const int sx = k >> 4, cp = k & 15; v[e] = (sx <= t) ? KT[((t - sx) << 8) + (c << 4) + cp] : 0.f; }
                else if (k < 320) { const int p = k - 256; v[e] = CR[c * 64 + p] * APr[(t + 1) * 64 + p] - CI[c * 64 + p] * APi[(t + 1) * 64 + p]; }
                else { const int p = k - 320; v[e] = -(CR[c * 64 + p] * APi[(t + 1) * 64 + p] + CI[c * 64 + p] * APr[(t + 1) * 64 + p]); } }
            *(unsigned*)(b3 + (size_t)n * 384 + 2 * kp) = pk2(v[0], v[1]); }
        bf16* b1 = B1 + (size_t)g * 256 * 256;
        for (int idx = X.tid; idx < 256 * 128; idx += 512) { const int n = idx >> 7, kp = idx & 127; float v[2] = {0.f, 0.f};
            if (n < 128) { const int ri = n >> 6, p = n & 63;
#pragma unroll
                for (int e = 0; e < 2; ++e) { const int k = 2 * kp + e, sx = k >> 4, cp = k & 15; const float ar_ = APr[(15 - sx) * 64 + p], ai_ = APi[(15 - sx) * 64 + p], br_ = BBr[p * 16 + cp], bi_ = BBi[p * 16 + cp];
                    v[e] = ri ? (ar_ * bi_ + ai_ * br_) : (ar_ * br_ - ai_ * bi_); } }
            *(unsigned*)(b1 + (size_t)n * 256 + 2 * kp) = pk2(v[0], v[1]); }
    }
    __syncthreads();
}
__device__ __forceinline__ void ph_s5_carry(const Ctx& X, const float* S5C, const float* E, bf16* AG) {
    const float* AT16R = S5C; const float* AT16I = S5C + G5 * P5;
    const int lane = X.lane;
    for (int it = X.gw; it < G5 * NB; it += X.NGW) {
        const int g = it >> 2, b = it & 3; const float ar = AT16R[g * 64 + lane], ai = AT16I[g * 64 + lane];
        const float* er = E + (size_t)(g * 1024 + b * 256) * 128 + lane; bf16* hrow = AG + (size_t)(g * 1024 + b * 256) * 384 + 256 + lane;
        float hr = 0.f, hi = 0.f;
        for (int k0 = 0; k0 < 256; k0 += 16) { float e0[16], e1[16];
#pragma unroll
            for (int q = 0; q < 16; ++q) { e0[q] = er[(size_t)(k0 + q) * 128]; e1[q] = er[(size_t)(k0 + q) * 128 + 64]; }
#pragma unroll
            for (int q = 0; q < 16; ++q) { hrow[(size_t)(k0 + q) * 384] = (bf16)f2bf(hr); hrow[(size_t)(k0 + q) * 384 + 64] = (bf16)f2bf(hi);
                const float nr = ar * hr - ai * hi + e0[q], ni = ar * hi + ai * hr + e1[q]; hr = nr; hi = ni; } }
    }
}
namespace att {
typedef short bf16x8 __attribute__((ext_vector_type(8)));
typedef short s16x4 __attribute__((ext_vector_type(4)));
typedef float f32x16 __attribute__((ext_vector_type(16)));
constexpr int KVBLK = 64, SHM_K = KVBLK * HD * 2, SHM_V = SHM_K;
constexpr int OFF_V = 0, OFF_K = 2 * SHM_V, OFF_WS = 2 * SHM_V + 2 * SHM_K, OFF_FLAG = OFF_WS + NWAVES * 256;
#define KSWZ(row, colB) ((row) * 256 + ((colB) ^ (((row) & 7) << 4)))
__device__ __forceinline__ int v_st(int k, int c) { const int kk = (k & ~0xC) | ((k & 4) << 1) | ((k & 8) >> 1); return ((kk >> 3) * 4 + (c >> 5)) * 512 + ((kk & 7) * 32 + (c & 31)) * 2; }
__device__ __forceinline__ int v_rd_base(int lane) { return ((lane & 3) << 3) | (((lane >> 2) & 3) << 6) | (((lane >> 4) & 1) << 5) | (((lane >> 5) & 1) << 8); }
constexpr int v_rd_off(int d0, int ks, int half) { return d0 * 512 + ks * 4096 + half * 2048; }
__device__ __forceinline__ int crow(int r, int hi) { return (r & 3) + 8 * (r >> 2) + 4 * hi; }
__device__ __forceinline__ unsigned cvtpk(float lo, float hi) { unsigned r; asm volatile("v_cvt_pk_bf16_f32 %0, %1, %2" : "=v"(r) : "v"(lo), "v"(hi)); return r; }
#define ATT_PK4(P, B_, OUT) do { unsigned a0 = cvtpk(P[B_+0], P[B_+1]), a1 = cvtpk(P[B_+2], P[B_+3]);                          \
        unsigned b0 = cvtpk(P[B_+4], P[B_+5]), b1 = cvtpk(P[B_+6], P[B_+7]);                                             \
        auto r0 = __builtin_amdgcn_permlane32_swap(a0, b0, false, false); auto r1 = __builtin_amdgcn_permlane32_swap(a1, b1, false, false); \
        v4u w = {r0[0], r1[0], r0[1], r1[1]}; OUT = *reinterpret_cast<bf16x8*>(&w); } while (0)

__device__ __forceinline__ void qkt(f32x16& p0, f32x16& p1, const LAS char* Kt, int r32, int hi, const bf16x8* qr) {
    p0 = f32x16{}; p1 = f32x16{};
    const LAS char* kb[4];
#pragma unroll
    for (int dd = 0; dd < 4; ++dd) kb[dd] = Kt + KSWZ(r32, (dd * 16 + hi * 8) * 2);
#pragma unroll
    for (int d0 = 0; d0 < 8; ++d0) { const LAS char* a = kb[d0 & 3] + (d0 >> 2) * 128;
        const bf16x8 b0 = *reinterpret_cast<const LAS bf16x8*>(a);
        const bf16x8 b1 = *reinterpret_cast<const LAS bf16x8*>(a + 32 * 256);
        p0 = __builtin_amdgcn_mfma_f32_32x32x16_bf16(b0, qr[d0], p0, 0, 0, 0);
        p1 = __builtin_amdgcn_mfma_f32_32x32x16_bf16(b1, qr[d0], p1, 0, 0, 0); }
}
__device__ __forceinline__ void pv_tile(f32x16* o, int vb0, bf16x8 pa0, bf16x8 pa1, bf16x8 pa2, bf16x8 pa3) {
#define ATT_TRRD(dst, off) asm volatile("ds_read_b64_tr_b16 %0, %1 offset:%2" : "=&v"(dst) : "v"(vb0), "i"(off) : "memory")
#define ATT_PV_D0(d0) do { s16x4 l0, l1, l2, l3, h0, h1, h2, h3; constexpr int b_ = v_rd_off(d0, 0, 0); \
        ATT_TRRD(l0, b_); ATT_TRRD(h0, b_ + 2048); ATT_TRRD(l1, b_ + 4096); ATT_TRRD(h1, b_ + 6144); ATT_TRRD(l2, b_ + 8192); ATT_TRRD(h2, b_ + 10240); ATT_TRRD(l3, b_ + 12288); ATT_TRRD(h3, b_ + 14336); \
        asm volatile("s_waitcnt lgkmcnt(0)" ::: "memory"); __builtin_amdgcn_sched_barrier(0);   \
        o[d0] = __builtin_amdgcn_mfma_f32_32x32x16_bf16((bf16x8){l0[0], l0[1], l0[2], l0[3], h0[0], h0[1], h0[2], h0[3]}, pa0, o[d0], 0, 0, 0);   \
        o[d0] = __builtin_amdgcn_mfma_f32_32x32x16_bf16((bf16x8){l1[0], l1[1], l1[2], l1[3], h1[0], h1[1], h1[2], h1[3]}, pa1, o[d0], 0, 0, 0);   \
        o[d0] = __builtin_amdgcn_mfma_f32_32x32x16_bf16((bf16x8){l2[0], l2[1], l2[2], l2[3], h2[0], h2[1], h2[2], h2[3]}, pa2, o[d0], 0, 0, 0);   \
        o[d0] = __builtin_amdgcn_mfma_f32_32x32x16_bf16((bf16x8){l3[0], l3[1], l3[2], l3[3], h3[0], h3[1], h3[2], h3[3]}, pa3, o[d0], 0, 0, 0); } while (0)
    ATT_PV_D0(0); ATT_PV_D0(1); ATT_PV_D0(2); ATT_PV_D0(3);
#undef ATT_PV_D0
#undef ATT_TRRD
}
__device__ __forceinline__ void store_o_rows(const f32x16* o, float scale, __amdgpu_buffer_rsrc_t rO, unsigned rowoff, unsigned soff) {
#pragma unroll
    for (int d0 = 0; d0 < 4; ++d0) {
        unsigned gx[4], gy[4];
#pragma unroll
        for (int g = 0; g < 4; ++g) { gx[g] = cvtpk(o[d0][4 * g] * scale, o[d0][4 * g + 1] * scale); gy[g] = cvtpk(o[d0][4 * g + 2] * scale, o[d0][4 * g + 3] * scale); }
#pragma unroll
        for (int k = 0; k < 4; k += 2) {
            auto rx = __builtin_amdgcn_permlane32_swap(gx[k], gx[k + 1], false, false); auto ry = __builtin_amdgcn_permlane32_swap(gy[k], gy[k + 1], false, false);
            const v4u w = {rx[0], ry[0], rx[1], ry[1]};
            __builtin_amdgcn_raw_buffer_store_b128(w, rO, rowoff + (unsigned)(d0 * 64 + k * 16), soff, 0); }
    }
}
template <bool NEEDMASK>
__device__ __forceinline__ void sb_tile(f32x16& p0, f32x16& p1, float& R, int dq, int hi) {
    float G[8];
#pragma unroll
    for (int half = 0; half < 2; ++half) {
        f32x16& p = half ? p1 : p0;
#pragma unroll
        for (int i = 0; i < 4; ++i) {
            float be[4], rc[4];
#pragma unroll
            for (int j = 0; j < 4; ++j) { const int c = j + 8 * i + 32 * half;
                const float e = __builtin_amdgcn_exp2f(p[4 * i + j]); rc[j] = __builtin_amdgcn_rcpf(1.0f + e); be[j] = 1.0f - rc[j];
                if (NEEDMASK) { const bool ok = c < dq; rc[j] = ok ? rc[j] : 1.0f; be[j] = ok ? be[j] : 0.0f; } }
            const float s2 = rc[3], s1 = s2 * rc[2], s0 = s1 * rc[1];
            G[4 * half + i] = s0 * rc[0];
            p[4 * i + 3] = be[3]; p[4 * i + 2] = be[2] * s2; p[4 * i + 1] = be[1] * s1; p[4 * i + 0] = be[0] * s0;
        }
    }
    float T[8], Pn[8];
#pragma unroll
    for (int g = 0; g < 8; ++g) { const U2 rr = swap_self(__builtin_bit_cast(unsigned, G[g]));
        const float lo = __builtin_bit_cast(float, rr.lo), up = __builtin_bit_cast(float, rr.up);
        T[g] = lo * up; Pn[g] = hi ? 1.0f : up; }
    float ST = 1.0f;
#pragma unroll
    for (int g = 7; g >= 0; --g) { const float A = R * ST * Pn[g]; f32x16& p = (g >> 2) ? p1 : p0; const int i = g & 3;
        p[4 * i + 0] *= A; p[4 * i + 1] *= A; p[4 * i + 2] *= A; p[4 * i + 3] *= A;
        ST *= T[g]; }
    R *= ST;
}

__device__ __forceinline__ bool R_any_alive(float R) { return __any(R != 0.0f) != 0; }
template <int MODE, bool STAGGER>
__device__ __forceinline__ void attn_phase(const Ctx& X, const bf16* QN, const bf16* KN, const bf16* VN, const unsigned* BITS, bf16* O) {
    const int tid = X.tid, wid = X.wave, lane = X.lane, r32 = lane & 31, hi = lane >> 5;
    LAS char* lds = (LAS char*)(X.lds + RING_OFF);
    const bool late = STAGGER && wid >= 4;
    LAS char* V_lds = lds; LAS char* K_lds = lds + 3 * SHM_V;
    volatile LAS unsigned* flags = (volatile LAS unsigned*)(lds + 3 * SHM_V + 2 * SHM_K);
    const int sr = tid >> 4, sc = (tid & 15) * 8, vst0 = v_st(sr, sc), vst1 = v_st(32 + sr, sc), kws = KSWZ(sr, sc * 2);
    const int vbase = (int)(uintptr_t)V_lds + v_rd_base(lane);
    const unsigned voff0 = (unsigned)(sr * D + sc) * 2u, voff1 = voff0 + 32u * D * 2u;
    const unsigned qoff = (unsigned)((wid * 32 + r32) * D + hi * 8) * 2u;
    const unsigned boff = (unsigned)(wid * 32 + r32) * 512u;
    const __amdgpu_buffer_rsrc_t rK = __builtin_amdgcn_make_buffer_rsrc((void*)KN, (short)0, M * D * 2, 0x00020000);
    const __amdgpu_buffer_rsrc_t rV = __builtin_amdgcn_make_buffer_rsrc((void*)VN, (short)0, M * D * 2, 0x00020000);
    const __amdgpu_buffer_rsrc_t rQ = __builtin_amdgcn_make_buffer_rsrc((void*)QN, (short)0, M * D * 2, 0x00020000);
    const __amdgpu_buffer_rsrc_t rO = __builtin_amdgcn_make_buffer_rsrc((void*)O, (short)0, M * D * 2, 0x00020000);
    const __amdgpu_buffer_rsrc_t rB = __builtin_amdgcn_make_buffer_rsrc((void*)(MODE == 1 ? (const void*)BITS : (const void*)QN), (short)0, M * 128 * 4, 0x00020000);
    for (int slot = X.vcu; slot < 256; slot += X.G) {
        const int bh = slot >> 2, sub = slot & 3, b = bh >> 4, h = bh & 15;
        const unsigned kvso = (unsigned)((b * S) * D + h * HD) * 2u;
        for (int qi = 0; qi < 4; ++qi) {
            const int qb = (qi == 0) ? sub : (qi == 1) ? 7 - sub : (qi == 2) ? 8 + sub : 15 - sub;
            const int P0 = qb * 256, NT = P0 / KVBLK + 4;
            const int qlo = P0 + wid * 32, qpos = qlo + r32;
            const unsigned qso = (unsigned)((b * S + P0) * D + h * HD) * 2u, bso = (unsigned)(b * S + P0) * 512u;
            bf16x8 qr[8];
#pragma unroll
            for (int d0 = 0; d0 < 8; ++d0) { const v4u q4 = __builtin_amdgcn_raw_buffer_load_b128(rQ, qoff + d0 * 32u, qso, 0); qr[d0] = __builtin_bit_cast(bf16x8, q4); }
            f32x16 o[4] = {};
            float R = 1.0f, m_reg = -1e30f, l_reg = 0.f;
            bf16x8 st_k0, st_k1, st_v0, st_v1;
#define ATT_KB(t) ((MODE == 0) ? (NT - 1 - (t)) * KVBLK : (t) * KVBLK)
#define ATT_LOAD(kb_) do { const unsigned so_ = kvso + (unsigned)(kb_) * (D * 2u); \
                           st_k0 = __builtin_bit_cast(bf16x8, __builtin_amdgcn_raw_buffer_load_b128(rK, voff0, so_, 0)); st_k1 = __builtin_bit_cast(bf16x8, __builtin_amdgcn_raw_buffer_load_b128(rK, voff1, so_, 0)); \
                           st_v0 = __builtin_bit_cast(bf16x8, __builtin_amdgcn_raw_buffer_load_b128(rV, voff0, so_, 0)); st_v1 = __builtin_bit_cast(bf16x8, __builtin_amdgcn_raw_buffer_load_b128(rV, voff1, so_, 0)); } while (0)
#define ATT_WRITE(kbf, vbf) do { *reinterpret_cast<LAS bf16x8*>(K_lds + (kbf) * SHM_K + kws) = st_k0; *reinterpret_cast<LAS bf16x8*>(K_lds + (kbf) * SHM_K + kws + 32 * 256) = st_k1; \
                           *reinterpret_cast<LAS bf16x8*>(V_lds + (vbf) * SHM_V + vst0) = st_v0; *reinterpret_cast<LAS bf16x8*>(V_lds + (vbf) * SHM_V + vst1) = st_v1; } while (0)
            __syncthreads();
            ATT_LOAD(ATT_KB(0)); ATT_WRITE(0, 0);
            bf16x8 pa0, pa1, pa2, pa3; bool pend = false; int vb = 0, vbp = 0;
            unsigned mw0 = 0u, mw1 = 0u;
            if (MODE == 1) { const v2u bw = __builtin_amdgcn_raw_buffer_load_b64(rB, boff, bso, 0); mw0 = bw.x; mw1 = bw.y; }
            __syncthreads();
            for (int t = 0; t < NT; ++t) {
                const int kb = ATT_KB(t), buf = t & 1;
                const bool more = t + 1 < NT;
                if (more) ATT_LOAD(ATT_KB(t + 1));
                unsigned nw0 = 0u, nw1 = 0u;
                if (MODE == 1 && more) { const v2u bw = __builtin_amdgcn_raw_buffer_load_b64(rB, boff, bso + (unsigned)((kb + KVBLK) >> 5) * 4u, 0); nw0 = bw.x; nw1 = bw.y; }
                if (late && pend) { pv_tile(o, vbase + vbp * SHM_V, pa0, pa1, pa2, pa3); pend = false; }
                const bool act = (MODE == 0) ? (kb < qlo + 31 && R_any_alive(R)) : (kb <= qlo + 31);
                if (act) {
                    f32x16 p0, p1;
                    qkt(p0, p1, K_lds + buf * SHM_K, r32, hi, qr);
                    if (MODE == 0) {
                        if (kb + KVBLK - 1 >= qlo) sb_tile<true>(p0, p1, R, qpos - kb - 4 * hi, hi); else sb_tile<false>(p0, p1, R, 0, hi);
                    } else {
                        const float NEG = -__builtin_inff();
                        const unsigned s0 = mw0 >> (4 * hi), s1 = mw1 >> (4 * hi);
#pragma unroll
                        for (int r = 0; r < 16; ++r) { const unsigned bit = 1u << ((r & 3) + 8 * (r >> 2)); p0[r] = (s0 & bit) ? p0[r] : NEG; p1[r] = (s1 & bit) ? p1[r] : NEG; }
                        float pmax = p0[0];
#pragma unroll
                        for (int r = 1; r < 16; ++r) pmax = fmaxf(pmax, p0[r]);
#pragma unroll
                        for (int r = 0; r < 16; ++r) pmax = fmaxf(pmax, p1[r]);
                        pmax = swap_max(pmax);
                        const float mn = fmaxf(m_reg, pmax), alpha = __builtin_amdgcn_exp2f(m_reg - mn); m_reg = mn;
                        float ps = 0.f;
#pragma unroll
                        for (int r = 0; r < 16; ++r) { p0[r] = __builtin_amdgcn_exp2f(p0[r] - mn); p1[r] = __builtin_amdgcn_exp2f(p1[r] - mn); ps += p0[r] + p1[r]; }
                        ps = swap_add(ps);
                        l_reg = l_reg * alpha + ps;
                        if (__any(alpha < 1.0f)) {
#pragma unroll
                            for (int d_ = 0; d_ < 4; ++d_) o[d_] *= alpha; }
                    }
                    ATT_PK4(p0, 0, pa0); ATT_PK4(p0, 8, pa1); ATT_PK4(p1, 0, pa2); ATT_PK4(p1, 8, pa3);
                    if (!late) pv_tile(o, vbase + vb * SHM_V, pa0, pa1, pa2, pa3); else { pend = true; vbp = vb; }
                }
                const int vbn = (vb == 2) ? 0 : vb + 1;
                if (more) ATT_WRITE(buf ^ 1, vbn);
                mw0 = nw0; mw1 = nw1;
                if (MODE == 0) { if (lane == 0) flags[buf * 8 + wid] = R_any_alive(R) ? 1u : 0u; }
                __syncthreads();
                if (MODE == 0) { unsigned alive = 0u;
#pragma unroll
                    for (int w = 0; w < 8; ++w) alive |= flags[buf * 8 + w];
                    if (alive == 0u) break; }
                vb = vbn;
            }
            if (late && pend) pv_tile(o, vbase + vbp * SHM_V, pa0, pa1, pa2, pa3);
            const unsigned oso = (unsigned)((b * S + qlo) * D + h * HD) * 2u;
            store_o_rows(o, (MODE == 1) ? __builtin_amdgcn_rcpf(l_reg) : 1.0f, rO, (unsigned)(r32 * D) * 2u + (unsigned)hi * 16u, oso);
#undef ATT_KB
#undef ATT_LOAD
#undef ATT_WRITE
        }
    }
}
__device__ __forceinline__ void dsa_mask(f32x16& p0, f32x16& p1, unsigned w0, unsigned w1, int hi) {
    const float NEG = -__builtin_inff(); const unsigned s0 = w0 >> (4 * hi), s1 = w1 >> (4 * hi);
#pragma unroll
    for (int r = 0; r < 16; ++r) { const unsigned bit = 1u << ((r & 3) + 8 * (r >> 2)); p0[r] = (s0 & bit) ? p0[r] : NEG; p1[r] = (s1 & bit) ? p1[r] : NEG; }
}
__device__ __forceinline__ void dsa_partial(f32x16& p0, f32x16& p1, float& m_reg, float& mn, float& alpha) {
    float pmax = p0[0];
#pragma unroll
    for (int r = 1; r < 16; ++r) pmax = fmaxf(pmax, p0[r]);
#pragma unroll
    for (int r = 0; r < 16; ++r) pmax = fmaxf(pmax, p1[r]);
    pmax = swap_max(pmax);
    if (__all(pmax - m_reg <= 8.0f)) { mn = m_reg; alpha = 1.0f; }
    else { mn = fmaxf(m_reg, pmax); alpha = __builtin_amdgcn_exp2f(m_reg - mn); m_reg = mn; }
#pragma unroll
    for (int r = 0; r < 16; ++r) p0[r] = __builtin_amdgcn_exp2f(p0[r] - mn);
}
__device__ __forceinline__ void dsa_finish(f32x16& p0, f32x16& p1, float mn, float alpha, float& l_reg, bf16x8& pa0, bf16x8& pa1, bf16x8& pa2, bf16x8& pa3) {
#pragma unroll
    for (int r = 0; r < 16; ++r) p1[r] = __builtin_amdgcn_exp2f(p1[r] - mn);
    float ps = 0.f;
#pragma unroll
    for (int r = 0; r < 16; ++r) ps += p0[r];
#pragma unroll
    for (int r = 0; r < 16; ++r) ps += p1[r];
    ps = swap_add(ps);
    l_reg = l_reg * alpha + ps;
    ATT_PK4(p0, 0, pa0); ATT_PK4(p0, 8, pa1); ATT_PK4(p1, 0, pa2); ATT_PK4(p1, 8, pa3);
}
__device__ __forceinline__ void attn_dsa_pipelined(const Ctx& X, const bf16* QN, const bf16* KN, const bf16* VN, const unsigned* BITS, bf16* O) {
    const int tid = X.tid, wid = X.wave, lane = X.lane, r32 = lane & 31, hi = lane >> 5;
    LAS char* lds = (LAS char*)(X.lds + RING_OFF);
    LAS char* V_lds = lds + OFF_V; LAS char* K_lds = lds + OFF_K;
    LAS float* wsl = (LAS float*)(lds + OFF_WS) + wid * 64;
    const int sr = tid >> 4, sc = (tid & 15) * 8, vst0 = v_st(sr, sc), vst1 = v_st(32 + sr, sc), kws = KSWZ(sr, sc * 2);
    const int vbase = (int)(uintptr_t)V_lds + v_rd_base(lane);
    const unsigned voff0 = (unsigned)(sr * D + sc) * 2u, voff1 = voff0 + 32u * D * 2u;
    const unsigned qoff = (unsigned)((wid * 32 + r32) * D + hi * 8) * 2u;
    const unsigned boff = (unsigned)(wid * 32 + r32) * 512u;
    const __amdgpu_buffer_rsrc_t rK = __builtin_amdgcn_make_buffer_rsrc((void*)KN, (short)0, M * D * 2, 0x00020000);
    const __amdgpu_buffer_rsrc_t rV = __builtin_amdgcn_make_buffer_rsrc((void*)VN, (short)0, M * D * 2, 0x00020000);
    const __amdgpu_buffer_rsrc_t rQ = __builtin_amdgcn_make_buffer_rsrc((void*)QN, (short)0, M * D * 2, 0x00020000);
    const __amdgpu_buffer_rsrc_t rO = __builtin_amdgcn_make_buffer_rsrc((void*)O, (short)0, M * D * 2, 0x00020000);
    const __amdgpu_buffer_rsrc_t rB = __builtin_amdgcn_make_buffer_rsrc((void*)BITS, (short)0, M * 128 * 4, 0x00020000);
    for (int slot = X.vcu; slot < 256; slot += X.G) {
        const int bh = slot >> 2, sub = slot & 3, b = bh >> 4, h = bh & 15;
        const unsigned kvso = (unsigned)((b * S) * D + h * HD) * 2u;
        for (int qi = 0; qi < 4; ++qi) {
            const int qb = (qi == 0) ? sub : (qi == 1) ? 7 - sub : (qi == 2) ? 8 + sub : 15 - sub;
            const int P0 = qb * 256, NT = P0 / KVBLK + 4;
            const int qlo = P0 + wid * 32;
            const unsigned qso = (unsigned)((b * S + P0) * D + h * HD) * 2u, bso = (unsigned)(b * S + P0) * 512u;
            bf16x8 qr[8];
#pragma unroll
            for (int d0 = 0; d0 < 8; ++d0) { const v4u q4 = __builtin_amdgcn_raw_buffer_load_b128(rQ, qoff + d0 * 32u, qso, 0); qr[d0] = __builtin_bit_cast(bf16x8, q4); }
            f32x16 o[4] = {};
            float m_reg = -1e30f, l_reg = 0.f;
            bf16x8 st_k0, st_k1, st_v0, st_v1; v2u mwn = {0u, 0u};
#define DSA_LOAD(t_) do { const unsigned so_ = kvso + (unsigned)((t_) * KVBLK) * (D * 2u); \
                          st_k0 = __builtin_bit_cast(bf16x8, __builtin_amdgcn_raw_buffer_load_b128(rK, voff0, so_, 0)); st_k1 = __builtin_bit_cast(bf16x8, __builtin_amdgcn_raw_buffer_load_b128(rK, voff1, so_, 0)); \
                          st_v0 = __builtin_bit_cast(bf16x8, __builtin_amdgcn_raw_buffer_load_b128(rV, voff0, so_, 0)); st_v1 = __builtin_bit_cast(bf16x8, __builtin_amdgcn_raw_buffer_load_b128(rV, voff1, so_, 0)); \
                          mwn = __builtin_amdgcn_raw_buffer_load_b64(rB, boff, bso + (unsigned)(t_) * 8u, 0); } while (0)
#define DSA_WRITE(bf) do { *reinterpret_cast<LAS bf16x8*>(K_lds + (bf) * SHM_K + kws) = st_k0; *reinterpret_cast<LAS bf16x8*>(K_lds + (bf) * SHM_K + kws + 32 * 256) = st_k1; \
                           *reinterpret_cast<LAS bf16x8*>(V_lds + (bf) * SHM_V + vst0) = st_v0; *reinterpret_cast<LAS bf16x8*>(V_lds + (bf) * SHM_V + vst1) = st_v1; } while (0)
#define DSA_ACT(t_) ((t_) * KVBLK <= qlo + 31)
#define DSA_RESC(a) do { if (__any((a) < 1.0f)) { _Pragma("unroll") for (int d_ = 0; d_ < 4; ++d_) o[d_] *= (a); } } while (0)
            f32x16 pA0, pA1, pB0, pB1; float mnA = 0.f, mnB = 0.f, alA = 1.f, alB = 1.f; bf16x8 pa0, pa1, pa2, pa3; unsigned mw0, mw1;
            __syncthreads();
            DSA_LOAD(0); DSA_WRITE(0); mw0 = mwn.x; mw1 = mwn.y;
            DSA_LOAD(1);
            __syncthreads();
            qkt(pA0, pA1, K_lds, r32, hi, qr);
            DSA_WRITE(1);
            dsa_mask(pA0, pA1, mw0, mw1, hi); dsa_partial(pA0, pA1, m_reg, mnA, alA);
            mw0 = mwn.x; mw1 = mwn.y;
            __syncthreads();
#define DSA_HALF(PX0, PX1, mnX, alX, PY0, PY1, mnY, alY, t_, KB, VB, SB_) do { \
                const bool actx = DSA_ACT(t_), acty = DSA_ACT((t_) - 1); \
                if (actx) qkt(PX0, PX1, K_lds + (KB) * SHM_K, r32, hi, qr); \
                if (acty) dsa_finish(PY0, PY1, mnY, alY, l_reg, pa0, pa1, pa2, pa3); \
                if ((t_) + 1 < NT) DSA_LOAD((t_) + 1); \
                if (acty) pv_tile(o, vbase + (VB) * SHM_V, pa0, pa1, pa2, pa3); \
                if (actx) { dsa_mask(PX0, PX1, mw0, mw1, hi); dsa_partial(PX0, PX1, m_reg, mnX, alX); } else { alX = 1.0f; } \
                mw0 = mwn.x; mw1 = mwn.y; \
                __syncthreads(); \
                if ((t_) + 1 < NT) DSA_WRITE(SB_); \
                if (actx) DSA_RESC(alX); \
                __syncthreads(); } while (0)
            for (int t = 1; t + 1 < NT; t += 2) {
                DSA_HALF(pB0, pB1, mnB, alB, pA0, pA1, mnA, alA, t, 1, 0, 0);
                DSA_HALF(pA0, pA1, mnA, alA, pB0, pB1, mnB, alB, t + 1, 0, 1, 1);
            }
            { const bool actx = DSA_ACT(NT - 1), acty = DSA_ACT(NT - 2);
              if (actx) qkt(pB0, pB1, K_lds + SHM_K, r32, hi, qr);
              if (acty) { dsa_finish(pA0, pA1, mnA, alA, l_reg, pa0, pa1, pa2, pa3); pv_tile(o, vbase, pa0, pa1, pa2, pa3); }
              if (actx) { dsa_mask(pB0, pB1, mw0, mw1, hi); dsa_partial(pB0, pB1, m_reg, mnB, alB); DSA_RESC(alB);
                          dsa_finish(pB0, pB1, mnB, alB, l_reg, pa0, pa1, pa2, pa3); pv_tile(o, vbase + SHM_V, pa0, pa1, pa2, pa3); } }
            const unsigned oso = (unsigned)((b * S + qlo) * D + h * HD) * 2u;
            store_o_rows(o, __builtin_amdgcn_rcpf(l_reg), rO, (unsigned)(r32 * D) * 2u + (unsigned)hi * 16u, oso);
#undef DSA_LOAD
#undef DSA_WRITE
#undef DSA_ACT
#undef DSA_RESC
#undef DSA_HALF
        }
    }
}
}
struct Args { const void* in[27]; float* out; unsigned char* ws; };
typedef const void* cvp_t;
__device__ __forceinline__ const void* karg(int i) {
    unsigned long long a = (unsigned long long)__builtin_amdgcn_kernarg_segment_ptr(); asm volatile("" : "+s"(a));
    return ((const __attribute__((address_space(4))) cvp_t*)a)[i];
}
enum { I_X = 0, I_C, I_POS, I_LN1G, I_LN2G, I_ADAW, I_ADAB, I_W1, I_W2, I_SBWIN, I_SBQG, I_SBKG, I_SBWOUT, I_S5WIN, I_S5LRE, I_S5LIM, I_S5LOGDT, I_S5BRE, I_S5BIM,
       I_S5CRE, I_S5CIM, I_S5D, I_S5WGLU, I_DSAWIN, I_DSAQG, I_DSAKG, I_DSAWOUT };

__global__ void __launch_bounds__(NWAVES * 64, 2) fwd_kernel(Args args) {
    extern __shared__ __attribute__((aligned(16))) unsigned char lds_raw[];
    Ctx X;
    X.lds = (LAS unsigned char*)lds_raw;
    X.tid = threadIdx.x; X.lane = X.tid & 63; X.wave = __builtin_amdgcn_readfirstlane(X.tid >> 6);
    X.G = gridDim.x; { const int bx = blockIdx.x; X.vcu = (X.G % 8 == 0) ? (bx % 8) * (X.G / 8) + bx / 8 : bx; }
    X.gw = X.vcu * NWAVES + X.wave; X.NGW = X.G * NWAVES;
    unsigned* ctl = (unsigned*)(args.ws + WS_CTL);
    for (int u = X.tid; u < (LDS_BYTES - LDSCTL_OFF) / 4; u += NWAVES * 64) ((LAS unsigned*)(X.lds + LDSCTL_OFF))[u] = 0u;
    __syncthreads();
    volatile LAS unsigned* MISC = (volatile LAS unsigned*)(X.lds + MISC_OFF);
    XcdBarrier bar = xcd_barrier_post(ctl + CW_BAR, MISC + 8);
#define GRID_BAR() do { XcdBarrier bb_ = bar; asm volatile("" : "+s"(bb_.x), "+s"(bb_.bar)); const Ctx xb_ = fresh(X); xcd_barrier(bb_, xb_.tid == 0); } while (0)

#define INF(i) ((const float*)karg(i))
#define WSP(T, off) ((T*)((unsigned char*)karg(28) + (off)))
#define XOUT ((float*)karg(27))
#define MOD WSP(float, WS_MOD)
#define S5C WSP(float, WS_S5C)
#define W1T WSP(bf16, WS_W1T)
#define W2T WSP(bf16, WS_W2T)
#define SBIN WSP(bf16, WS_SBIN)
#define SBOUT WSP(bf16, WS_SBOUT)
#define S5IN WSP(bf16, WS_S5IN)
#define S5GLU WSP(bf16, WS_S5GLU)
#define DSAIN WSP(bf16, WS_DSAIN)
#define DSAOUT WSP(bf16, WS_DSAOUT)
#define H WSP(bf16, WS_H)
#define BIG WSP(float, WS_BIG)
#define QN WSP(bf16, WS_QN)
#define KN WSP(bf16, WS_KN)
#define VN WSP(bf16, WS_VN)
#define OB WSP(bf16, WS_O)
#define QI WSP(bf16, WS_QI)
#define KI WSP(bf16, WS_KI)
#define WI WSP(float, WS_WI)
#define BITS WSP(unsigned, WS_BITS)
#define E5 WSP(float, WS_E)
#define AG WSP(bf16, WS_AG)
#define XH WSP(_Float16, WS_XH)
#define B1S WSP(bf16, WS_B1)
#define B3S WSP(bf16, WS_B3)
    LAS unsigned char* ring = X.lds + RING_OFF;

    _Pragma("unroll 1") for (int rpro_ = 0; rpro_ < REP_PRO; ++rpro_) {
    _Pragma("unroll 1") for (int rep_ = 0; rep_ < REP_MOD; ++rep_) ph_mod(fresh(X), INF(I_C), INF(I_ADAW), INF(I_ADAB), MOD);
    _Pragma("unroll 1") for (int rep_ = 0; rep_ < REP_S5PRE; ++rep_)
    ph_s5_pre(fresh(X), INF(I_S5LRE), INF(I_S5LIM), INF(I_S5LOGDT), INF(I_S5BRE), INF(I_S5BIM), INF(I_S5CRE), INF(I_S5CIM), S5C, B1S, B3S);
    int trot = 0;
    _Pragma("unroll 1") for (int rep_ = 0; rep_ < REP_TR; ++rep_) {
    for (int l = 0; l < NL - 1; ++l) {
        { const Ctx Y = fresh(X); tr_matrix(Y, INF(I_W1) + (size_t)l * D * FF, D, FF, FF, W1T + (size_t)l * FF * D, 0, trot, Y.gw, Y.NGW); }
        { const Ctx Y = fresh(X); tr_matrix(Y, INF(I_W2) + (size_t)l * FF * D, FF, D, D, W2T + (size_t)l * D * FF, 0, trot, Y.gw, Y.NGW); }
    }
    for (int j = 0; j < 2; ++j) {
        { const Ctx Y = fresh(X); tr_matrix(Y, INF(I_SBWIN) + (size_t)j * D * 3 * D, D, 3 * D, 3 * D, SBIN + (size_t)j * 3 * D * D, TR_QKV, trot, Y.gw, Y.NGW); }
        { const Ctx Y = fresh(X); tr_matrix(Y, INF(I_SBWOUT) + (size_t)j * D * D, D, D, D, SBOUT + (size_t)j * D * D, 0, trot, Y.gw, Y.NGW); }
    }
    { const Ctx Y = fresh(X); tr_matrix(Y, INF(I_S5WIN), D, D, D, S5IN, 0, trot, Y.gw, Y.NGW); }
    { const Ctx Y = fresh(X); tr_matrix(Y, INF(I_S5WGLU), D, 2 * D, 2 * D, S5GLU, TR_GLU, trot, Y.gw, Y.NGW); }
    { const Ctx Y = fresh(X); tr_matrix(Y, INF(I_DSAWIN), D, DSA_N, DSA_NP, DSAIN, TR_DSA, trot, Y.gw, Y.NGW); }
    ph_rope_tables(fresh(X), (const int*)karg(I_POS), WSP(float, WS_CS), WSP(float, WS_CS2));
    { const Ctx Y = fresh(X); tr_matrix(Y, INF(I_DSAWOUT), D, D, D, DSAOUT, 0, trot, Y.gw, Y.NGW); }
    }
    GRID_BAR();
    }

#define XCUR ((l == 0) ? INF(I_X) : (const float*)XOUT)
    for (int l = 0; l < NL; ++l) {
        const int kind = l % 3, jm = l / 3;
        _Pragma("unroll 1") for (int rep_ = 0; rep_ < REP_LN; ++rep_) { if (l == 0) ph_ln_mod(fresh(X), INF(I_X), INF(I_LN1G) + (size_t)l * D, (MOD + (size_t)l * NB * 6 * D), 0, D, H); else ph_ln_mod_h(fresh(X), XH, INF(I_LN1G) + (size_t)l * D, (MOD + (size_t)l * NB * 6 * D), 0, D, H); GRID_BAR(); }
        if (kind == 1) {
            pg8::Gemm g{H, S5IN, M, D, D}; pg8::StaticOrder So; So.init(M, D, X.G, (int)blockIdx.x, WGM_S5U);
            pg8::EpiS5U Ep{AG};
            _Pragma("unroll 1") for (int rep_ = 0; rep_ < REP_S5U; ++rep_) {
            pg8::gemm_phase<pg8::EpiS5U, pg8::StaticOrder, true, true>(ring, g, So, Ep, X.wave);
            GRID_BAR(); }
        } else {
            const bf16* Bt = kind == 0 ? SBIN + (size_t)jm * 3 * D * D : DSAIN;
            const int N = kind == 0 ? 3 * D : DSA_NP;
            pg8::Gemm g{H, Bt, M, N, D}; pg8::StaticOrder So; So.init(M, N, X.G, (int)blockIdx.x, WGM_QKV);
            pg8::EpiQkv Ep{QN, KN, VN, QI, KI, WI, kind == 0 ? INF(I_SBQG) + jm * HD : INF(I_DSAQG), kind == 0 ? INF(I_SBKG) + jm * HD : INF(I_DSAKG), WSP(float, WS_CS), WSP(float, WS_CS2), kind == 2 ? 1 : 0, QSCALE, EPS,
                           (PG8_LAS float*)(X.lds + EPI_OFF)};
            _Pragma("unroll 1") for (int rep_ = 0; rep_ < REP_QKV; ++rep_) {
            Ep.skip = (EPI_NULL && rep_ < REP_QKV - 1) ? 1 : 0;
            pg8::gemm_phase<pg8::EpiQkv, pg8::StaticOrder, true, true>(ring, g, So, Ep, X.wave);
            if (l == 2) {
                const int nun = (M / 256) * (DSA_NP / 256), rounds = (nun + X.G - 1) / X.G; int fi = nun - (rounds - 1) * X.G; if (fi >= X.G) fi = 0;
                if ((int)blockIdx.x >= fi) { int drot = 0; const Ctx Y = fresh(X); const int dgw = ((int)blockIdx.x - fi) * NWAVES + Y.wave, dn = (Y.G - fi) * NWAVES;
                    tr_matrix(Y, INF(I_W1) + (size_t)3 * D * FF, D, FF, FF, W1T + (size_t)3 * FF * D, 0, drot, dgw, dn);
                    tr_matrix(Y, INF(I_W2) + (size_t)3 * FF * D, FF, D, D, W2T + (size_t)3 * D * FF, 0, drot, dgw, dn);
                }
            }
            GRID_BAR(); }
        }
        if (kind == 0) {
            _Pragma("unroll 1") for (int rep_ = 0; rep_ < REP_ATT_SB; ++rep_) { att::attn_phase<0, SB_STAG>(fresh(X), QN, KN, VN, nullptr, OB); GRID_BAR(); }
        } else if (kind == 1) {
            { pg8::Gemm g{AG, B1S, G5 * 1024, 256, 256, 384, 256}; pg8::GroupOrder So{X.G, (int)blockIdx.x};
              pg8::EpiS5E Ep{E5};
              _Pragma("unroll 1") for (int rep_ = 0; rep_ < REP_S5A; ++rep_) {
              pg8::gemm_phase<pg8::EpiS5E, pg8::GroupOrder, true, true>(ring, g, So, Ep, X.wave); if (rep_ < REP_S5A - 1) GRID_BAR(); } }
            GRID_BAR();
            _Pragma("unroll 1") for (int rep_ = 0; rep_ < REP_CARRY; ++rep_) { ph_s5_carry(fresh(X), S5C, E5, AG);
            GRID_BAR(); }
            { pg8::Gemm g{AG, B3S, G5 * 1024, 256, 384, 384, 384}; pg8::GroupOrder So{X.G, (int)blockIdx.x};
              pg8::EpiS5Out Ep{__builtin_amdgcn_make_buffer_rsrc((void*)AG, (short)0, G5 * 1024 * 384 * 2, 0x00020000), __builtin_amdgcn_make_buffer_rsrc((void*)OB, (short)0, M * D * 2, 0x00020000), __builtin_amdgcn_make_buffer_rsrc((void*)INF(I_S5D), (short)0, D * 4, 0x00020000)};
              _Pragma("unroll 1") for (int rep_ = 0; rep_ < REP_S5B; ++rep_) {
              pg8::gemm_phase<pg8::EpiS5Out, pg8::GroupOrder, true, true>(ring, g, So, Ep, X.wave); if (rep_ < REP_S5B - 1) GRID_BAR(); } }
            GRID_BAR();
        } else {
            _Pragma("unroll 1") for (int rep_ = 0; rep_ < REP_IDX; ++rep_) { ph_idx_scores(fresh(X), QI, KI, WI, BIG, BITS); GRID_BAR(); }
            _Pragma("unroll 1") for (int rep_ = 0; rep_ < REP_ATT_DSA; ++rep_) {
#if DSA_VARIANT == 0
            att::attn_dsa_pipelined(fresh(X), QN, KN, VN, BITS, OB);
#elif DSA_VARIANT == 1
            att::attn_phase<1, true>(fresh(X), QN, KN, VN, BITS, OB);
#else
            att::attn_phase<1, false>(fresh(X), QN, KN, VN, BITS, OB);
#endif
            GRID_BAR(); }
        }
        if (kind == 1) {
            pg8::Gemm g{OB, S5GLU, M, 2 * D, D, 0, 0}; pg8::StaticOrder So; So.init(M, 2 * D, X.G, (int)blockIdx.x, WGM_GLU);
            _Pragma("unroll 1") for (int rep_ = 0; rep_ < REP_OUT; ++rep_) {
            pg8::EpiGluRes Ep{XH, rep_ == REP_OUT - 1 ? XH : WSP(_Float16, WS_QN), (MOD + (size_t)l * NB * 6 * D) + 2 * D, 6 * D};
            pg8::gemm_phase<pg8::EpiGluRes, pg8::StaticOrder, true, true, true>(ring, g, So, Ep, X.wave); if (rep_ < REP_OUT - 1) GRID_BAR(); }
        } else {
            const bf16* Bt = kind == 0 ? SBOUT + (size_t)jm * D * D : DSAOUT;
            pg8::Gemm g{OB, Bt, M, D, D}; pg8::StaticOrder So; So.init(M, D, X.G, (int)blockIdx.x, WGM_OUT);
            _Pragma("unroll 1") for (int rep_ = 0; rep_ < REP_OUT; ++rep_) {
            pg8::EpiRes Ep{l == 0 ? (const void*)INF(I_X) : (const void*)XH, rep_ == REP_OUT - 1 ? (void*)XH : (void*)WSP(_Float16, WS_QN), (MOD + (size_t)l * NB * 6 * D) + 2 * D, 6 * D, l == 0 ? 1 : 0, 0};
            pg8::gemm_phase<pg8::EpiRes, pg8::StaticOrder, true, true>(ring, g, So, Ep, X.wave); if (rep_ < REP_OUT - 1) GRID_BAR(); }
        }
        GRID_BAR();
        _Pragma("unroll 1") for (int rep_ = 0; rep_ < REP_LN; ++rep_) { ph_ln_mod_h(fresh(X), XH, INF(I_LN2G) + (size_t)l * D, (MOD + (size_t)l * NB * 6 * D), 3 * D, 4 * D, H); GRID_BAR(); }
        _Pragma("unroll 1") for (int rep_ = 0; rep_ < REP_MLP; ++rep_) {
#define XDST(fin) ((fin) ? (l == NL - 1 ? (void*)(XOUT + r0 * D) : (void*)(XH + r0 * D)) : (l == NL - 1 ? (void*)(WSP(float, WS_QN) + r0 * D) : (void*)(WSP(_Float16, WS_QN) + r0 * D)))
#if MLP_VARIANT >= 1
        _Pragma("unroll 1") for (int st = 0; st < 3; ++st) {
            const int first_up = (MLP_VARIANT == 2 && st == 1) ? ((int)blockIdx.x & 1) : 0;
            _Pragma("unroll 1") for (int sub = 0; sub < 2; ++sub) {
            if ((sub ^ first_up) == 0) { if (st > 0) {
                const int hf = st - 1; const size_t r0 = (size_t)hf * (M / 2);
                pg8::Gemm g{(const bf16*)BIG + (size_t)hf * (M / 2) * FF, W2T + (size_t)l * D * FF, M / 2, D, FF}; pg8::StaticOrder So; So.init(M / 2, D, X.G, (int)blockIdx.x, WGM_W2);
                pg8::EpiRes Ep{XH + r0 * D, XDST(rep_ == REP_MLP - 1), (MOD + (size_t)l * NB * 6 * D) + 5 * D + (size_t)hf * 2 * 6 * D, 6 * D, 0, l == NL - 1 ? 1 : 0};
                pg8::gemm_phase<pg8::EpiRes, pg8::StaticOrder, true, true>(ring, g, So, Ep, X.wave);
            } } else { if (st < 2) {
                const int hf = st; const size_t r0 = (size_t)hf * (M / 2);
                pg8::Gemm g{H + r0 * D, W1T + (size_t)l * FF * D, M / 2, FF, D}; pg8::StaticOrder So; So.init(M / 2, FF, X.G, (int)blockIdx.x, WGM_W1);
                pg8::EpiRelu2 Ep{(bf16*)BIG + (size_t)hf * (M / 2) * FF, FF};
                pg8::gemm_phase<pg8::EpiRelu2, pg8::StaticOrder, true, true>(ring, g, So, Ep, X.wave);
            } }
            if (sub == 0 && st == 1) { VM_WAIT(); __syncthreads(); }
            }
            if (l + 1 < NL || st < 2 || rep_ < REP_MLP - 1) GRID_BAR();
        }
#else
        _Pragma("unroll 1") for (int hf = 0; hf < 2; ++hf) {
            const size_t r0 = (size_t)hf * (M / 2);
            {
                pg8::Gemm g{H + r0 * D, W1T + (size_t)l * FF * D, M / 2, FF, D}; pg8::StaticOrder So; So.init(M / 2, FF, X.G, (int)blockIdx.x, WGM_W1);
                pg8::EpiRelu2 Ep{(bf16*)BIG, FF};
                _Pragma("unroll 1") for (int r2_ = 0; r2_ < REP_W1; ++r2_) {
                Ep.skip = (EPI_NULL && r2_ < REP_W1 - 1) ? 1 : 0;
                pg8::gemm_phase<pg8::EpiRelu2, pg8::StaticOrder, true, true>(ring, g, So, Ep, X.wave);
                GRID_BAR(); }
            }
            {
                pg8::Gemm g{(const bf16*)BIG, W2T + (size_t)l * D * FF, M / 2, D, FF}; pg8::StaticOrder So; So.init(M / 2, D, X.G, (int)blockIdx.x, WGM_W2);
                _Pragma("unroll 1") for (int r2_ = 0; r2_ < REP_W2; ++r2_) {
                pg8::EpiRes Ep{XH + r0 * D, XDST(rep_ == REP_MLP - 1 && r2_ == REP_W2 - 1), (MOD + (size_t)l * NB * 6 * D) + 5 * D + (size_t)hf * 2 * 6 * D, 6 * D, 0, l == NL - 1 ? 1 : 0};
                pg8::gemm_phase<pg8::EpiRes, pg8::StaticOrder, true, true>(ring, g, So, Ep, X.wave);
                if (l + 1 < NL || hf == 0 || rep_ < REP_MLP - 1 || r2_ < REP_W2 - 1) GRID_BAR(); }
            }
        }
#endif
        }
    }
    if (__hip_atomic_load(ctl + CW_BAR + XB_TMO, __ATOMIC_RELAXED, __HIP_MEMORY_SCOPE_AGENT) != 0u) {
        VM_WAIT(); __syncthreads();
        const float q = __builtin_nanf(""); const Ctx Xe = fresh(X);
        for (size_t i = (size_t)blockIdx.x * 512 + Xe.tid; i < (size_t)M * D; i += (size_t)X.G * 512) XOUT[i] = q;
    }
#undef GRID_BAR
}

extern "C" void kernel_launch(void* const* d_in, const int* in_sizes, int n_in, void* d_out, int out_size, void* d_ws, size_t ws_size, hipStream_t stream) {
    static int grid = 0;
    if (grid == 0) {
        if (n_in != 27 || in_sizes[0] != M * D || out_size != M * D || ws_size < WS_END) {
            fprintf(stderr, "kernel_launch: built for 27 inputs, x/out of %d floats, >= %zu bytes of workspace; got n_in %d, in0 %d, out %d, ws %zu; nothing launched\n", M * D, (size_t)WS_END, n_in, n_in > 0 ? in_sizes[0] : -1, out_size, ws_size);
            grid = -1; return; }
        int dev = 0, cus = 0, per_cu = 0;
        if (hipGetDevice(&dev) != hipSuccess || hipDeviceGetAttribute(&cus, hipDeviceAttributeMultiprocessorCount, dev) != hipSuccess) { fprintf(stderr, "kernel_launch: device query failed\n"); grid = -1; return; }
        if (hipFuncSetAttribute((const void*)fwd_kernel, hipFuncAttributeMaxDynamicSharedMemorySize, LDS_BYTES) != hipSuccess) { fprintf(stderr, "kernel_launch: hipFuncSetAttribute failed\n"); grid = -1; return; }
        if (hipOccupancyMaxActiveBlocksPerMultiprocessor(&per_cu, (const void*)fwd_kernel, NWAVES * 64, LDS_BYTES) != hipSuccess || per_cu < 1) {
            fprintf(stderr, "kernel_launch: occupancy query reports %d workgroups per CU for %d B of LDS; nothing launched\n", per_cu, LDS_BYTES); (void)hipGetLastError(); grid = -1; return; }
        grid = cus;
    }
    if (grid < 0) return;
    if (hipMemsetAsync((char*)d_ws + WS_CTL, 0, CTL_ZERO_BYTES, stream) != hipSuccess) { fprintf(stderr, "kernel_launch: memset failed\n"); return; }
    Args a{};
    for (int i = 0; i < 27; ++i) a.in[i] = d_in[i];
    a.out = (float*)d_out; a.ws = (unsigned char*)d_ws;
    hipLaunchKernelGGL(fwd_kernel, dim3(grid), dim3(NWAVES * 64), LDS_BYTES, stream, a);
    const hipError_t le = hipPeekAtLastError();
    if (le != hipSuccess) fprintf(stderr, "kernel_launch: launch failed: %s (grid %d)\n", hipGetErrorName(le), grid);
}
```

Measured before the change: 7.134 ms.

## Widen epilogue stores, deepen LN prefetch, overlap W1 transpose with S5 carry

Several independent changes. The GLU, S5E and QKV/DSA epilogues switch to the permuted accumulator layout, so each lane stores 8 contiguous values in one wide store instead of several narrow ones, and the transpose mapping is updated to match. The LN+modulate phases now split waves across batches and keep several rows of loads in flight (LN_AHEAD). The S5 carry loop loads 64 rows at a time, and the DSA mask uses bitwise selects. The layer-2 W1 transpose moves off the up-front transpose phase and onto CUs left idle during the S5 carry phase. Together these aim to cut store and load instruction counts and hide idle time, at the cost of more register pressure from the deeper prefetch buffers and larger carry arrays.

```diff
diff --git a/kernel.hip b/kernel.hip
--- a/kernel.hip
+++ b/kernel.hip
@@ -29,6 +29,7 @@
 #define REP_S5B 1
 #define REP_S5U 1
 #define REP_OUT 1
+#define LN_AHEAD 5
 namespace pg8 {
 #define PG8_LAS __attribute__((address_space(3)))
 typedef unsigned short bf16_t;
@@ -137,25 +138,26 @@
     }
 };
 struct EpiGluRes {
-    static constexpr bool PERM = false, AFTER_DRAIN = false;
+    static constexpr bool PERM = true, AFTER_DRAIN = false;
     const _Float16* base; _Float16* out; const float* gate; int gpitch;
     __device__ __forceinline__ void operator()(const f32x4 (&acc)[2][2][4][2], const Unit& u, int wr, int wc, int fr, int fq) const {
-        const int row0 = u.pm * BM + wr * 64 + fr, col0 = u.pn * HALF + wc * 32 + 4 * fq;
+        const int row0 = u.pm * BM + wr * 64 + fr, col0 = u.pn * HALF + wc * 32 + 8 * fq;
         const float* gp = gate + (size_t)(u.pm >> 4) * gpitch + col0;
         f32x4 gv[2];
 #pragma unroll
-        for (int n = 0; n < 2; ++n) gv[n] = *(const f32x4*)(gp + n * 16);
+        for (int n = 0; n < 2; ++n) gv[n] = *(const f32x4*)(gp + n * 4);
 #pragma unroll
         for (int ai = 0; ai < 2; ++ai)
 #pragma unroll
             for (int m = 0; m < 4; ++m) { const size_t off = (size_t)(row0 + ai * HALF + m * 16) * 2048 + col0;
-#pragma unroll
-                for (int n = 0; n < 2; ++n) { const h16x4 hv = *(const h16x4*)(base + off + n * 16); const f32x4 bs = {(float)hv[0], (float)hv[1], (float)hv[2], (float)hv[3]};
+                const h16x8 hv = *(const h16x8*)(base + off); h16x8 o;
+#pragma unroll
+                for (int n = 0; n < 2; ++n) { const f32x4 bs = {(float)hv[4 * n], (float)hv[4 * n + 1], (float)hv[4 * n + 2], (float)hv[4 * n + 3]};
                     const f32x4 a = acc[ai][0][m][n], g = acc[ai][1][m][n]; f32x4 y;
 #pragma unroll
                     for (int j = 0; j < 4; ++j) y[j] = a[j] * __builtin_amdgcn_rcpf(1.0f + __builtin_amdgcn_exp2f(-1.4426950408889634f * g[j]));
-                    const f32x4 r = bs + gv[n] * y; h16x4 o; o[0] = (_Float16)r[0]; o[1] = (_Float16)r[1]; o[2] = (_Float16)r[2]; o[3] = (_Float16)r[3];
-                    *(h16x4*)(out + off + n * 16) = o; }
+                    const f32x4 r = bs + gv[n] * y; o[4 * n] = (_Float16)r[0]; o[4 * n + 1] = (_Float16)r[1]; o[4 * n + 2] = (_Float16)r[2]; o[4 * n + 3] = (_Float16)r[3]; }
+                *(h16x8*)(out + off) = o;
                 if (m == 3) asm volatile("" ::: "memory"); }
     }
 };
@@ -181,16 +183,16 @@
     }
 };
 struct EpiS5E {
-    static constexpr bool PERM = false, AFTER_DRAIN = false;
+    static constexpr bool PERM = true, AFTER_DRAIN = false;
     float* E;
     __device__ __forceinline__ void operator()(const f32x4 (&acc)[2][2][4][2], const Unit& u, int wr, int wc, int fr, int fq) const {
-        const int row0 = u.pm * BM + wr * 64 + fr, col0 = wc * 32 + 4 * fq;
+        const int row0 = u.pm * BM + wr * 64 + fr, col0 = wc * 32 + 8 * fq;
 #pragma unroll
         for (int ai = 0; ai < 2; ++ai)
 #pragma unroll
             for (int m = 0; m < 4; ++m) { float* rowp = E + (size_t)(row0 + ai * HALF + m * 16) * 128 + col0;
 #pragma unroll
-                for (int n = 0; n < 2; ++n) *(f32x4*)(rowp + n * 16) = acc[ai][0][m][n]; }
+                for (int n = 0; n < 2; ++n) *(f32x4*)(rowp + n * 4) = acc[ai][0][m][n]; }
     }
 };
 struct EpiS5Out {
@@ -234,7 +236,37 @@
     __device__ __forceinline__ void operator()(const f32x4 (&acc)[2][2][4][2], const Unit& u, int wr, int wc, int fr, int fq) const {
         if (skip) return;
         const int row0 = u.pm * BM + wr * 64 + fr, lrow0 = wr * 64 + fr, sec = u.pn >> 3;
-        if (sec < 2) {
+        if (sec < 2 && dsa) {
+            const int xidx = ((fr + 16 * fq) ^ 32) << 2, hd = wc >> 1;
+#pragma unroll
+            for (int ai = 0; ai < 2; ++ai)
+#pragma unroll
+                for (int m = 0; m < 4; ++m) { float ss = 0.f;
+#pragma unroll
+                    for (int bj = 0; bj < 2; ++bj) { const f32x4 a = acc[ai][bj][m][0], b = acc[ai][bj][m][1];
+                        ss += ((a[0] * a[0] + a[1] * a[1]) + (a[2] * a[2] + a[3] * a[3])) + ((b[0] * b[0] + b[1] * b[1]) + (b[2] * b[2] + b[3] * b[3])); }
+                    ss += __builtin_bit_cast(float, (unsigned)__builtin_amdgcn_ds_swizzle(__builtin_bit_cast(int, ss), (16 << 10) | 0x1F));
+                    ss += __builtin_bit_cast(float, __builtin_amdgcn_ds_bpermute(xidx, __builtin_bit_cast(int, ss)));
+                    if (fq == 0) P[((ai * HALF + lrow0 + m * 16) * 2 + hd) * 2 + (wc & 1)] = ss; }
+            asm volatile("s_waitcnt lgkmcnt(0)" ::: "memory"); __builtin_amdgcn_s_barrier(); asm volatile("" ::: "memory");
+            int d0 = 32 * (wc & 1) + 8 * fq; asm volatile("" : "+v"(d0));
+            const float* gp = sec ? gk : gq;
+            const f32x4 ga0 = *(const f32x4*)(gp + d0), ga1 = *(const f32x4*)(gp + d0 + 4), gb0 = *(const f32x4*)(gp + 64 + d0), gb1 = *(const f32x4*)(gp + 68 + d0);
+            bf16_t* dst = (sec ? KN : QN) + (size_t)((u.pn & 7) * 2 + hd) * 128 + d0; const float qs = sec ? 1.0f : QS;
+#pragma unroll
+            for (int ai = 0; ai < 2; ++ai)
+#pragma unroll
+                for (int m = 0; m < 4; ++m) { const int lrow = ai * HALF + lrow0 + m * 16; const size_t row = (size_t)(row0 + ai * HALF + m * 16);
+                    const float* cp = CS + row * 128 + d0;
+                    const f32x4 cs0 = *(const f32x4*)cp, cs1 = *(const f32x4*)(cp + 4), sn0 = *(const f32x4*)(cp + 64), sn1 = *(const f32x4*)(cp + 68);
+                    const float p0 = P[(lrow * 2 + hd) * 2], p1 = P[(lrow * 2 + hd) * 2 + 1];
+                    const float r = qs * __builtin_amdgcn_rsqf((p0 + p1) * (1.0f / 128.0f) + eps);
+                    const f32x4 ya0 = acc[ai][0][m][0] * r * ga0, ya1 = acc[ai][0][m][1] * r * ga1, yb0 = acc[ai][1][m][0] * r * gb0, yb1 = acc[ai][1][m][1] * r * gb1;
+                    const f32x4 oa0 = ya0 * cs0 - yb0 * sn0, oa1 = ya1 * cs1 - yb1 * sn1, ob0 = yb0 * cs0 + ya0 * sn0, ob1 = yb1 * cs1 + ya1 * sn1;
+                    u32x4 wa, wb; wa.x = cvt_pk_bf16(oa0[0], oa0[1]); wa.y = cvt_pk_bf16(oa0[2], oa0[3]); wa.z = cvt_pk_bf16(oa1[0], oa1[1]); wa.w = cvt_pk_bf16(oa1[2], oa1[3]);
+                    wb.x = cvt_pk_bf16(ob0[0], ob0[1]); wb.y = cvt_pk_bf16(ob0[2], ob0[3]); wb.z = cvt_pk_bf16(ob1[0], ob1[1]); wb.w = cvt_pk_bf16(ob1[2], ob1[3]);
+                    *(u32x4*)(dst + row * 2048) = wa; *(u32x4*)(dst + row * 2048 + 64) = wb; }
+        } else if (sec < 2) {
             const int xidx = ((fr + 16 * fq) ^ 32) << 2;
 #pragma unroll
             for (int ai = 0; ai < 2; ++ai)
@@ -247,32 +279,20 @@
                         ss += __builtin_bit_cast(float, __builtin_amdgcn_ds_bpermute(xidx, __builtin_bit_cast(int, ss)));
                         if (fq == 0) P[((ai * HALF + lrow0 + m * 16) * 2 + bj) * 4 + wc] = ss; }
             asm volatile("s_waitcnt lgkmcnt(0)" ::: "memory"); __builtin_amdgcn_s_barrier(); asm volatile("" ::: "memory");
-            int d0 = 16 * wc + 4 * fq; asm volatile("" : "+v"(d0));
+            int d0 = 32 * wc + 8 * fq; asm volatile("" : "+v"(d0));
             const float* gp = sec ? gk : gq;
-            const f32x4 g0 = *(const f32x4*)(gp + d0), g1 = *(const f32x4*)(gp + 64 + d0);
-            const f32x4 h0 = *(const f32x4*)(gp + 2 * d0), h1 = *(const f32x4*)(gp + 2 * d0 + 4);
+            const f32x4 h0 = *(const f32x4*)(gp + d0), h1 = *(const f32x4*)(gp + d0 + 4);
             bf16_t* dst = (sec ? KN : QN) + (size_t)(u.pn & 7) * 256 + d0; const float qs = sec ? 1.0f : QS;
 #pragma unroll
             for (int ai = 0; ai < 2; ++ai)
 #pragma unroll
                 for (int m = 0; m < 4; ++m) { const int lrow = ai * HALF + lrow0 + m * 16; const size_t row = (size_t)(row0 + ai * HALF + m * 16);
-                    if (dsa) {
-                        const f32x4 cs = *(const f32x4*)(CS + row * 128 + d0), sn = *(const f32x4*)(CS + row * 128 + 64 + d0);
-#pragma unroll
-                        for (int bj = 0; bj < 2; ++bj) { const f32x4 pp = *(const PG8_LAS f32x4*)(P + (lrow * 2 + bj) * 4);
-                            const float r = qs * __builtin_amdgcn_rsqf(((pp[0] + pp[1]) + (pp[2] + pp[3])) * (1.0f / 128.0f) + eps);
-                            const f32x4 y0 = acc[ai][bj][m][0] * r * g0, y1 = acc[ai][bj][m][1] * r * g1;
-                            const f32x4 o0 = y0 * cs - y1 * sn, o1 = y1 * cs + y0 * sn;
-                            bf16_t* dp = dst + row * 2048 + bj * 128;
-                            *(unsigned long long*)dp = pk4(o0); *(unsigned long long*)(dp + 64) = pk4(o1); }
-                    } else {
-#pragma unroll
-                        for (int bj = 0; bj < 2; ++bj) { const f32x4 pp = *(const PG8_LAS f32x4*)(P + (lrow * 2 + bj) * 4);
-                            const float r = qs * __builtin_amdgcn_rsqf(((pp[0] + pp[1]) + (pp[2] + pp[3])) * (1.0f / 128.0f) + eps);
-                            const f32x4 y0 = acc[ai][bj][m][0] * r * h0, y1 = acc[ai][bj][m][1] * r * h1;
-                            u32x4 w; w.x = cvt_pk_bf16(y0[0], y0[1]); w.y = cvt_pk_bf16(y0[2], y0[3]); w.z = cvt_pk_bf16(y1[0], y1[1]); w.w = cvt_pk_bf16(y1[2], y1[3]);
-                            *(u32x4*)(dst + d0 + row * 2048 + bj * 128) = w; }
-                    } }
+#pragma unroll
+                    for (int bj = 0; bj < 2; ++bj) { const f32x4 pp = *(const PG8_LAS f32x4*)(P + (lrow * 2 + bj) * 4);
+                        const float r = qs * __builtin_amdgcn_rsqf(((pp[0] + pp[1]) + (pp[2] + pp[3])) * (1.0f / 128.0f) + eps);
+                        const f32x4 y0 = acc[ai][bj][m][0] * r * h0, y1 = acc[ai][bj][m][1] * r * h1;
+                        u32x4 w; w.x = cvt_pk_bf16(y0[0], y0[1]); w.y = cvt_pk_bf16(y0[2], y0[3]); w.z = cvt_pk_bf16(y1[0], y1[1]); w.w = cvt_pk_bf16(y1[2], y1[3]);
+                        *(u32x4*)(dst + row * 2048 + bj * 128) = w; } }
         } else if (sec == 2) {
             bf16_t* dst = VN + (size_t)(u.pn & 7) * 256 + 32 * wc + 8 * fq;
 #pragma unroll
@@ -284,17 +304,19 @@
                         u32x4 w; w.x = cvt_pk_bf16(v0[0], v0[1]); w.y = cvt_pk_bf16(v0[2], v0[3]); w.z = cvt_pk_bf16(v1[0], v1[1]); w.w = cvt_pk_bf16(v1[2], v1[3]);
                         *(u32x4*)(dst + row * 2048 + bj * 128) = w; } }
         } else if (u.pn < 28) {
-            const int d0 = 16 * (wc & 1) + 4 * fq;
+            const int d0 = 8 * fq;
 #pragma unroll
             for (int ai = 0; ai < 2; ++ai)
 #pragma unroll
                 for (int m = 0; m < 4; ++m) { const size_t row = (size_t)(row0 + ai * HALF + m * 16);
-                    const f32x4 cs = *(const f32x4*)(CS2 + row * 64 + d0), sn = *(const f32x4*)(CS2 + row * 64 + 32 + d0);
-#pragma unroll
-                    for (int bj = 0; bj < 2; ++bj) { const f32x4 y0 = acc[ai][bj][m][0], y1 = acc[ai][bj][m][1];
-                        const f32x4 o0 = y0 * cs - y1 * sn, o1 = y1 * cs + y0 * sn;
-                        bf16_t* dp = QI + row * 1024 + (size_t)((2 * (u.pn - 24) + bj) * 2 + (wc >> 1)) * 64 + d0;
-                        *(unsigned long long*)dp = pk4(o0); *(unsigned long long*)(dp + 32) = pk4(o1); } }
+                    const float* cp = CS2 + row * 64 + d0;
+                    const f32x4 cs0 = *(const f32x4*)cp, cs1 = *(const f32x4*)(cp + 4), sn0 = *(const f32x4*)(cp + 32), sn1 = *(const f32x4*)(cp + 36);
+                    const f32x4 ya0 = acc[ai][0][m][0], ya1 = acc[ai][0][m][1], yb0 = acc[ai][1][m][0], yb1 = acc[ai][1][m][1];
+                    const f32x4 oa0 = ya0 * cs0 - yb0 * sn0, oa1 = ya1 * cs1 - yb1 * sn1, ob0 = yb0 * cs0 + ya0 * sn0, ob1 = yb1 * cs1 + ya1 * sn1;
+                    u32x4 wa, wb; wa.x = cvt_pk_bf16(oa0[0], oa0[1]); wa.y = cvt_pk_bf16(oa0[2], oa0[3]); wa.z = cvt_pk_bf16(oa1[0], oa1[1]); wa.w = cvt_pk_bf16(oa1[2], oa1[3]);
+                    wb.x = cvt_pk_bf16(ob0[0], ob0[1]); wb.y = cvt_pk_bf16(ob0[2], ob0[3]); wb.z = cvt_pk_bf16(ob1[0], ob1[1]); wb.w = cvt_pk_bf16(ob1[2], ob1[3]);
+                    bf16_t* dp = QI + row * 1024 + (size_t)(4 * (u.pn - 24) + wc) * 64 + d0;
+                    *(u32x4*)dp = wa; *(u32x4*)(dp + 32) = wb; }
         } else {
             const int d0 = 16 * (wc & 1) + 4 * fq;
 #pragma unroll
@@ -590,10 +612,10 @@
     if (mode == TR_ID) return r < Nsrc ? r : -1;
     if (mode == TR_GLU) return ((r >> 7) & 1) * 2048 + (r >> 8) * 128 + (r & 127);
     const int q = r & 127, wc = q >> 5, n = (q >> 4) & 1, f4 = q & 15;
-    if (r < 4096 && mode == TR_DSA) return (r & ~127) + 16 * wc + f4 + 64 * n;
+    if (r < 4096 && mode == TR_DSA) return (r & ~255) + 128 * (wc >> 1) + 64 * ((r >> 7) & 1) + 32 * (wc & 1) + 2 * (f4 & 12) + 4 * n + (f4 & 3);
     if (r < 6144) return (r & ~127) + 32 * wc + 2 * (f4 & 12) + 4 * n + (f4 & 3);
     if (mode == TR_QKV) return -1;
-    if (r < 7168) return (r & ~127) + 64 * (wc >> 1) + 16 * (wc & 1) + f4 + 32 * n;
+    if (r < 7168) return (r & ~255) + 64 * wc + 32 * ((r >> 7) & 1) + 2 * (f4 & 12) + 4 * n + (f4 & 3);
     if (r < 7168 + 128) { if (wc < 2) return 7168 + 16 * wc + f4 + 32 * n; if (wc == 2 && n == 0) return 7232 + f4; }
     return -1;
 }
@@ -658,66 +680,75 @@
 }
 __device__ __forceinline__ void ph_ln_mod(const Ctx& X, const float* x, const float* lng, const float* modl, int sh_off, int sc_off, bf16* H) {
     const int lane = X.lane;
-    for (int b = 0; b < NB; ++b) {
-        if (X.gw >= S) break;
+    const int nbw = X.NGW / NB, b = X.gw / nbw, gwb = X.gw - b * nbw;
+    if (b < NB) {
         const float* mb = modl + (size_t)b * (6 * D);
         f32x4 ga[8], sh[8];
 #pragma unroll
         for (int j = 0; j < 8; ++j) { const int col = 4 * lane + 256 * j; ga[j] = *(const f32x4*)(lng + col) * (1.0f + *(const f32x4*)(mb + sc_off + col)); sh[j] = *(const f32x4*)(mb + sh_off + col); }
-        f32x4 vn[8];
-        { const f32x4* xr = (const f32x4*)(x + ((size_t)b * S + X.gw) * D) + lane;
-#pragma unroll
-          for (int j = 0; j < 8; ++j) vn[j] = xr[64 * j]; }
-        for (int t = X.gw; t < S; t += X.NGW) {
-            f32x4 v[8];
-#pragma unroll
-            for (int j = 0; j < 8; ++j) v[j] = vn[j];
-            if (t + X.NGW < S) { const f32x4* xr = (const f32x4*)(x + ((size_t)b * S + t + X.NGW) * D) + lane;
-#pragma unroll
-                for (int j = 0; j < 8; ++j) vn[j] = xr[64 * j]; }
-            float ss = 0.f;
-#pragma unroll
-            for (int j = 0; j < 8; ++j) ss += dot4(v[j], v[j]);
-            ss = wave_sum(ss);
-            const float r = 1.0f / sqrtf(ss * (1.0f / D) + EPS);
-            bf16* hrow = H + ((size_t)b * S + t) * D + 4 * lane;
-#pragma unroll
-            for (int j = 0; j < 8; ++j) { const f32x4 y = v[j] * r * ga[j] + sh[j];
-                v2u o; o.x = pk2(y.x, y.y); o.y = pk2(y.z, y.w);
-                *(v2u*)(hrow + 256 * j) = o; }
+        f32x4 vq[3][8];
+#pragma unroll
+        for (int q = 0; q < 2; ++q) { if (gwb + q * nbw < S) { const f32x4* xr = (const f32x4*)(x + ((size_t)b * S + gwb + q * nbw) * D) + lane;
+#pragma unroll
+            for (int j = 0; j < 8; ++j) vq[q][j] = xr[64 * j]; } }
+        for (int t3 = gwb; t3 < S; t3 += 3 * nbw) {
+#pragma unroll
+            for (int q = 0; q < 3; ++q) { const int t = t3 + q * nbw;
+                if (t < S) {
+                    if (t + 2 * nbw < S) { const f32x4* xr = (const f32x4*)(x + ((size_t)b * S + t + 2 * nbw) * D) + lane;
+#pragma unroll
+                        for (int j = 0; j < 8; ++j) vq[(q + 2) % 3][j] = xr[64 * j]; }
+                    float ss = 0.f;
+#pragma unroll
+                    for (int j = 0; j < 8; ++j) ss += dot4(vq[q][j], vq[q][j]);
+                    ss = wave_sum(ss);
+                    const float r = 1.0f / sqrtf(ss * (1.0f / D) + EPS);
+                    bf16* hrow = H + ((size_t)b * S + t) * D + 4 * lane;
+#pragma unroll
+                    for (int j = 0; j < 8; ++j) { const f32x4 y = vq[q][j] * r * ga[j] + sh[j];
+                        v2u o; o.x = pg8::cvt_pk_bf16(y.x, y.y); o.y = pg8::cvt_pk_bf16(y.z, y.w);
+                        *(v2u*)(hrow + 256 * j) = o; }
+                }
+            }
         }
     }
 }
 typedef _Float16 h16x8 __attribute__((ext_vector_type(8)));
 __device__ __forceinline__ void ph_ln_mod_h(const Ctx& X, const _Float16* x, const float* lng, const float* modl, int sh_off, int sc_off, bf16* H) {
     const int lane = X.lane;
-    for (int b = 0; b < NB; ++b) {
-        if (X.gw >= S) break;
+    const int nbw = X.NGW / NB, b = X.gw / nbw, gwb = X.gw - b * nbw;
+    if (b < NB) {
         const float* mb = modl + (size_t)b * (6 * D);
         f32x4 ga[8], sh[8];
 #pragma unroll
         for (int j = 0; j < 8; ++j) { const int col = 8 * lane + 512 * (j >> 1) + 4 * (j & 1); ga[j] = *(const f32x4*)(lng + col) * (1.0f + *(const f32x4*)(mb + sc_off + col)); sh[j] = *(const f32x4*)(mb + sh_off + col); }
-        h16x8 vn[4];
-        { const h16x8* xr = (const h16x8*)(x + ((size_t)b * S + X.gw) * D) + lane;
-#pragma unroll
-          for (int j = 0; j < 4; ++j) vn[j] = xr[64 * j]; }
-        for (int t = X.gw; t < S; t += X.NGW) {
-            f32x4 v[8];
-#pragma unroll
-            for (int j = 0; j < 4; ++j) { v[2 * j] = (f32x4){(float)vn[j][0], (float)vn[j][1], (float)vn[j][2], (float)vn[j][3]}; v[2 * j + 1] = (f32x4){(float)vn[j][4], (float)vn[j][5], (float)vn[j][6], (float)vn[j][7]}; }
-            if (t + X.NGW < S) { const h16x8* xr = (const h16x8*)(x + ((size_t)b * S + t + X.NGW) * D) + lane;
-#pragma unroll
-                for (int j = 0; j < 4; ++j) vn[j] = xr[64 * j]; }
-            float ss = 0.f;
-#pragma unroll
-            for (int j = 0; j < 8; ++j) ss += dot4(v[j], v[j]);
-            ss = wave_sum(ss);
-            const float r = 1.0f / sqrtf(ss * (1.0f / D) + EPS);
-            bf16* hrow = H + ((size_t)b * S + t) * D + 8 * lane;
-#pragma unroll
-            for (int j = 0; j < 4; ++j) { const f32x4 y0 = v[2 * j] * r * ga[2 * j] + sh[2 * j], y1 = v[2 * j + 1] * r * ga[2 * j + 1] + sh[2 * j + 1];
-                v4u o; o.x = pk2(y0.x, y0.y); o.y = pk2(y0.z, y0.w); o.z = pk2(y1.x, y1.y); o.w = pk2(y1.z, y1.w);
-                *(v4u*)(hrow + 512 * j) = o; }
+        h16x8 vq[LN_AHEAD + 1][4];
+#pragma unroll
+        for (int q = 0; q < LN_AHEAD; ++q) { if (gwb + q * nbw < S) { const h16x8* xr = (const h16x8*)(x + ((size_t)b * S + gwb + q * nbw) * D) + lane;
+#pragma unroll
+            for (int j = 0; j < 4; ++j) vq[q][j] = xr[64 * j]; } }
+        for (int t4 = gwb; t4 < S; t4 += (LN_AHEAD + 1) * nbw) {
+#pragma unroll
+            for (int q = 0; q < LN_AHEAD + 1; ++q) { const int t = t4 + q * nbw;
+                if (t < S) {
+                    if (t + LN_AHEAD * nbw < S) { const h16x8* xr = (const h16x8*)(x + ((size_t)b * S + t + LN_AHEAD * nbw) * D) + lane;
+#pragma unroll
+                        for (int j = 0; j < 4; ++j) vq[(q + LN_AHEAD) % (LN_AHEAD + 1)][j] = xr[64 * j]; }
+                    f32x4 v[8];
+#pragma unroll
+                    for (int j = 0; j < 4; ++j) { const h16x8 hv = vq[q][j]; v[2 * j] = (f32x4){(float)hv[0], (float)hv[1], (float)hv[2], (float)hv[3]}; v[2 * j + 1] = (f32x4){(float)hv[4], (float)hv[5], (float)hv[6], (float)hv[7]}; }
+                    float ss = 0.f;
+#pragma unroll
+                    for (int j = 0; j < 8; ++j) ss += dot4(v[j], v[j]);
+                    ss = wave_sum(ss);
+                    const float r = 1.0f / sqrtf(ss * (1.0f / D) + EPS);
+                    bf16* hrow = H + ((size_t)b * S + t) * D + 8 * lane;
+#pragma unroll
+                    for (int j = 0; j < 4; ++j) { const f32x4 y0 = v[2 * j] * r * ga[2 * j] + sh[2 * j], y1 = v[2 * j + 1] * r * ga[2 * j + 1] + sh[2 * j + 1];
+                        v4u o; o.x = pg8::cvt_pk_bf16(y0.x, y0.y); o.y = pg8::cvt_pk_bf16(y0.z, y0.w); o.z = pg8::cvt_pk_bf16(y1.x, y1.y); o.w = pg8::cvt_pk_bf16(y1.z, y1.w);
+                        *(v4u*)(hrow + 512 * j) = o; }
+                }
+            }
         }
     }
 }
@@ -927,11 +958,11 @@
         const int g = it >> 2, b = it & 3; const float ar = AT16R[g * 64 + lane], ai = AT16I[g * 64 + lane];
         const float* er = E + (size_t)(g * 1024 + b * 256) * 128 + lane; bf16* hrow = AG + (size_t)(g * 1024 + b * 256) * 384 + 256 + lane;
         float hr = 0.f, hi = 0.f;
-        for (int k0 = 0; k0 < 256; k0 += 16) { float e0[16], e1[16];
-#pragma unroll
-            for (int q = 0; q < 16; ++q) { e0[q] = er[(size_t)(k0 + q) * 128]; e1[q] = er[(size_t)(k0 + q) * 128 + 64]; }
-#pragma unroll
-            for (int q = 0; q < 16; ++q) { hrow[(size_t)(k0 + q) * 384] = (bf16)f2bf(hr); hrow[(size_t)(k0 + q) * 384 + 64] = (bf16)f2bf(hi);
+        for (int k0 = 0; k0 < 256; k0 += 64) { float e0[64], e1[64];
+#pragma unroll
+            for (int q = 0; q < 64; ++q) { e0[q] = er[(size_t)(k0 + q) * 128]; e1[q] = er[(size_t)(k0 + q) * 128 + 64]; }
+#pragma unroll
+            for (int q = 0; q < 64; ++q) { hrow[(size_t)(k0 + q) * 384] = (bf16)f2bf(hr); hrow[(size_t)(k0 + q) * 384 + 64] = (bf16)f2bf(hi);
                 const float nr = ar * hr - ai * hi + e0[q], ni = ar * hi + ai * hr + e1[q]; hr = nr; hi = ni; } }
     }
 }
@@ -1123,9 +1154,14 @@
     }
 }
 __device__ __forceinline__ void dsa_mask(f32x16& p0, f32x16& p1, unsigned w0, unsigned w1, int hi) {
-    const float NEG = -__builtin_inff(); const unsigned s0 = w0 >> (4 * hi), s1 = w1 >> (4 * hi);
-#pragma unroll
-    for (int r = 0; r < 16; ++r) { const unsigned bit = 1u << ((r & 3) + 8 * (r >> 2)); p0[r] = (s0 & bit) ? p0[r] : NEG; p1[r] = (s1 & bit) ? p1[r] : NEG; }
+    typedef unsigned u32x16 __attribute__((ext_vector_type(16)));
+    const unsigned NEGB = 0xff800000u; const int s0 = (int)(w0 >> (4 * hi)), s1 = (int)(w1 >> (4 * hi));
+    u32x16 b0 = __builtin_bit_cast(u32x16, p0), b1 = __builtin_bit_cast(u32x16, p1);
+#pragma unroll
+    for (int r = 0; r < 16; ++r) { const int pos = (r & 3) + 8 * (r >> 2);
+        const unsigned m0 = (unsigned)((s0 << (31 - pos)) >> 31), m1 = (unsigned)((s1 << (31 - pos)) >> 31);
+        b0[r] = (b0[r] & m0) | (NEGB & ~m0); b1[r] = (b1[r] & m1) | (NEGB & ~m1); }
+    p0 = __builtin_bit_cast(f32x16, b0); p1 = __builtin_bit_cast(f32x16, b1);
 }
 __device__ __forceinline__ void dsa_partial(f32x16& p0, f32x16& p1, float& m_reg, float& mn, float& alpha) {
     float pmax = p0[0];
@@ -1290,7 +1326,7 @@
     int trot = 0;
     _Pragma("unroll 1") for (int rep_ = 0; rep_ < REP_TR; ++rep_) {
     for (int l = 0; l < NL - 1; ++l) {
-        { const Ctx Y = fresh(X); tr_matrix(Y, INF(I_W1) + (size_t)l * D * FF, D, FF, FF, W1T + (size_t)l * FF * D, 0, trot, Y.gw, Y.NGW); }
+        if (l != 2) { const Ctx Y = fresh(X); tr_matrix(Y, INF(I_W1) + (size_t)l * D * FF, D, FF, FF, W1T + (size_t)l * FF * D, 0, trot, Y.gw, Y.NGW); }
         { const Ctx Y = fresh(X); tr_matrix(Y, INF(I_W2) + (size_t)l * FF * D, FF, D, D, W2T + (size_t)l * D * FF, 0, trot, Y.gw, Y.NGW); }
     }
     for (int j = 0; j < 2; ++j) {
@@ -1343,6 +1379,10 @@
               pg8::gemm_phase<pg8::EpiS5E, pg8::GroupOrder, true, true>(ring, g, So, Ep, X.wave); if (rep_ < REP_S5A - 1) GRID_BAR(); } }
             GRID_BAR();
             _Pragma("unroll 1") for (int rep_ = 0; rep_ < REP_CARRY; ++rep_) { ph_s5_carry(fresh(X), S5C, E5, AG);
+            {
+                const Ctx Y = fresh(X); const int busy = (G5 * NB + NWAVES - 1) / NWAVES, fi = busy < Y.G ? busy : 0;
+                if (Y.vcu >= fi) { int drot = 0; tr_matrix(Y, INF(I_W1) + (size_t)2 * D * FF, D, FF, FF, W1T + (size_t)2 * FF * D, 0, drot, (Y.vcu - fi) * NWAVES + Y.wave, (Y.G - fi) * NWAVES); }
+            }
             GRID_BAR(); }
             { pg8::Gemm g{AG, B3S, G5 * 1024, 256, 384, 384, 384}; pg8::GroupOrder So{X.G, (int)blockIdx.x};
               pg8::EpiS5Out Ep{__builtin_amdgcn_make_buffer_rsrc((void*)AG, (short)0, G5 * 1024 * 384 * 2, 0x00020000), __builtin_amdgcn_make_buffer_rsrc((void*)OB, (short)0, M * D * 2, 0x00020000), __builtin_amdgcn_make_buffer_rsrc((void*)INF(I_S5D), (short)0, D * 4, 0x00020000)};
@@ -1379,7 +1419,7 @@
 #define XDST(fin) ((fin) ? (l == NL - 1 ? (void*)(XOUT + r0 * D) : (void*)(XH + r0 * D)) : (l == NL - 1 ? (void*)(WSP(float, WS_QN) + r0 * D) : (void*)(WSP(_Float16, WS_QN) + r0 * D)))
 #if MLP_VARIANT >= 1
         _Pragma("unroll 1") for (int st = 0; st < 3; ++st) {
-            const int first_up = (MLP_VARIANT == 2 && st == 1) ? ((int)blockIdx.x & 1) : 0;
+            const int first_up = (MLP_VARIANT == 2 && st == 1) ? ((int)blockIdx.x & 1) : (MLP_VARIANT == 3 && st == 1) ? 1 : 0;
             _Pragma("unroll 1") for (int sub = 0; sub < 2; ++sub) {
             if ((sub ^ first_up) == 0) { if (st > 0) {
                 const int hf = st - 1; const size_t r0 = (size_t)hf * (M / 2);
```

Measured after the change: 7.017 ms. About the same (-1.6%).
